# Optimization experiments

Hardware: AMD Instinct MI355X
Metric: run time of the kernel (lower is better)

## Reference

```python
"""One layer of a hybrid decoder trunk with parallel gated token mixers.

Per layer (pre-RMSNorm, plain residual adds):
  1. a = RMSNorm(h); ONE combined input projection a @ w_in whose columns are
     partitioned among the HGRN2 head group (q, forget logits, input, output
     gate), the NSA head group (q, three K/V pairs, per-head branch gates) and
     the two per-channel merge gates.
     Branch A: HGRN2 gated linear recurrence with state expansion (chunkwise).
     Branch B: native sparse attention (compressed / selected / sliding window)
     with ALiBi.
     Each branch is projected to D_MODEL, merged by sigmoid gates computed from
     a, then ONE output projection; residual add.
  2. RMSNorm -> 4-head cross-attention into 256 memory tokens; residual add.
  3. RMSNorm -> SwiGLU FFN; residual add.
Final RMSNorm.

Inputs: x (BATCH, SEQ, D_MODEL), mem (BATCH, 256, D_MODEL), per-layer weights
stacked along a leading DEPTH axis. Output: (BATCH, SEQ, D_MODEL).
"""
import jax, jax.numpy as jnp
from jax import lax
import numpy as np

D_MODEL = 1024
BATCH = 8
SEQ = 2048
DEPTH = 1

N_MEM = 256
H_RNN = 8
RNN_KDIM = 128
RNN_VDIM = 128
RNN_WIDTH = H_RNN * RNN_KDIM
RNN_VWIDTH = H_RNN * RNN_VDIM
RNN_CHUNK = 64
H_ATT = 16
ATT_HD = 64
G_KV = 4
HG = H_ATT // G_KV
ATT_WIDTH = H_ATT * ATT_HD
KV_WIDTH = G_KV * ATT_HD
CMP_LEN = 32
CMP_STRIDE = 16
CMP_HIDDEN = 128
SLC_LEN = 64
SLC_TOPK = 8
WINDOW = 512
Q_BLOCK = 64
FORCE_BONUS = 1.0e4
H_X = 4
X_HD = 128
D_FF = -(-8 * D_MODEL // (3 * 256)) * 256
SPLIT_SIZES = (RNN_WIDTH, RNN_WIDTH, RNN_VWIDTH, RNN_VWIDTH,
               ATT_WIDTH, 6 * KV_WIDTH, 3 * H_ATT, D_MODEL, D_MODEL)
IN_WIDTH = sum(SPLIT_SIZES)


def rms_norm(x, g, eps=1e-6):
    xf = x.astype(jnp.float32)
    y = xf * lax.rsqrt(jnp.mean(xf * xf, axis=-1, keepdims=True) + eps)
    return (y * g.astype(jnp.float32)).astype(x.dtype)


def masked_softmax(s, mask):
    """Softmax over the last axis in float32; fully masked rows give zeros."""
    s = jnp.where(mask, s.astype(jnp.float32), -jnp.inf)
    m = jnp.max(s, axis=-1, keepdims=True)
    m = jnp.where(jnp.isfinite(m), m, 0.0)
    p = jnp.exp(s - m)
    d = jnp.sum(p, axis=-1, keepdims=True)
    return p / jnp.where(d > 0, d, 1.0)


def alibi_slopes(n):
    return 2.0 ** (-8.0 * jnp.arange(1, n + 1, dtype=jnp.float32) / n)


def hgrn2(q, f_logit, inp, og, lb, g_norm):
    """HGRN2: S_t = diag(f_t) S_{t-1} + (1-f_t) i_t^T, o_t = S_t^T q_t, chunkwise.
    q, f_logit: [B,T,H*K]; inp, og: [B,T,H*V]; lb: [H*K]. Returns [B,T,H*V]."""
    B, T, _ = q.shape
    C = RNN_CHUNK
    N = T // C
    f32 = jnp.float32
    lbf = lb.astype(f32)
    f = lbf + (1.0 - lbf) * jax.nn.sigmoid(f_logit.astype(f32))
    k = 1.0 - f
    logf = jnp.log(f)
    qa = jax.nn.silu(q.astype(f32))

    def chunks(t, d):
        return t.reshape(B, N, C, H_RNN, d).transpose(0, 3, 1, 2, 4)

    qc, kc, lc = chunks(qa, RNN_KDIM), chunks(k, RNN_KDIM), chunks(logf, RNN_KDIM)
    vc = chunks(inp.astype(f32), RNN_VDIM)
    b = jnp.cumsum(lc, axis=3)
    b_last = b[:, :, :, -1:, :]
    q_dec = qc * jnp.exp(b)
    k_dec = kc * jnp.exp(-b)
    k_end = kc * jnp.exp(b_last - b)
    causal = jnp.tril(jnp.ones((C, C), dtype=bool))
    A = jnp.where(causal, jnp.einsum('bhnck,bhnsk->bhncs', q_dec, k_dec), 0.0)
    o_intra = jnp.einsum('bhncs,bhnsv->bhncv', A, vc)
    U = jnp.einsum('bhnsk,bhnsv->nbhkv', k_end, vc)
    decay = jnp.exp(b_last[:, :, :, 0, :]).transpose(2, 0, 1, 3)[..., None]

    def step(S, xs):
        dec, u = xs
        return dec * S + u, S

    S0 = jnp.zeros((B, H_RNN, RNN_KDIM, RNN_VDIM), f32)
    _, S_prev = lax.scan(step, S0, (decay, U))
    o_inter = jnp.einsum('bhnck,nbhkv->bhncv', q_dec, S_prev)
    o = (o_intra + o_inter).transpose(0, 2, 3, 1, 4)
    o = rms_norm(o, g_norm) * jax.nn.silu(og.astype(f32).reshape(B, N, C, H_RNN, RNN_VDIM))
    return o.reshape(B, T, RNN_VWIDTH).astype(q.dtype)


def nsa(q, kv, gate_logits, pe_ck, w_ck1, w_ck2, pe_cv, w_cv1, w_cv2):
    """Native sparse attention with ALiBi. q: [B,T,H*D]; kv: [B,T,6*G*D];
    gate_logits: [B,T,H*3]. Returns [B,T,H*D]."""
    B, T, _ = q.shape
    n_sel = min(SLC_TOPK, T // SLC_LEN)
    pos = jnp.arange(T)
    slopes = alibi_slopes(H_ATT).reshape(1, G_KV, HG, 1, 1)
    qh = q.reshape(B, T, G_KV, HG, ATT_HD).transpose(0, 2, 3, 1, 4) * (ATT_HD ** -0.5)
    k_c, v_c, k_s, v_s, k_w, v_w = [
        t.reshape(B, T, G_KV, ATT_HD).transpose(0, 2, 1, 3) for t in jnp.split(kv, 6, axis=-1)]

    Nc = (T - CMP_LEN) // CMP_STRIDE + 1
    starts = CMP_STRIDE * jnp.arange(Nc)
    blk_idx = starts[:, None] + jnp.arange(CMP_LEN)[None, :]

    def compress(t, pe, w1, w2):
        blocks = (t[:, :, blk_idx] + pe).reshape(B, G_KV, Nc, CMP_LEN * ATT_HD)
        return jax.nn.silu(blocks @ w1) @ w2

    kc = compress(k_c, pe_ck, w_ck1, w_ck2)
    vc = compress(v_c, pe_cv, w_cv1, w_cv2)
    centre = starts + (CMP_LEN - 1) / 2.0
    ends = starts + CMP_LEN - 1
    s_c = jnp.einsum('bghtd,bgnd->bghtn', qh, kc) - slopes * (pos[:, None] - centre[None, :])
    p_c = masked_softmax(s_c, ends[None, :] <= pos[:, None])
    o_cmp = jnp.einsum('bghtn,bgnd->bghtd', p_c.astype(vc.dtype), vc)

    Ns = T // SLC_LEN
    s_start = SLC_LEN * jnp.arange(Ns)
    overlap = ((starts[:, None] + CMP_LEN > s_start[None, :]) &
               (starts[:, None] < s_start[None, :] + SLC_LEN)).astype(jnp.float32)
    imp = jnp.einsum('bgtn,ns->bgts', jnp.sum(p_c, axis=2), overlap)
    cur = pos // SLC_LEN
    jb = jnp.arange(Ns)
    valid = s_start[None, :] <= pos[:, None]
    forced = (jb[None, :] == 0) | (jb[None, :] == cur[:, None]) | (jb[None, :] == cur[:, None] - 1)
    score = jnp.where(valid, imp + jnp.where(forced, FORCE_BONUS, 0.0), -jnp.inf)
    _, sel = lax.top_k(score, n_sel)

    nQ = T // Q_BLOCK
    q_blocks = qh.reshape(B, G_KV, HG, nQ, Q_BLOCK, ATT_HD).transpose(3, 0, 1, 2, 4, 5)
    blk_ids = jnp.arange(nQ)

    Kb = k_s.reshape(B, G_KV, Ns, SLC_LEN, ATT_HD)
    Vb = v_s.reshape(B, G_KV, Ns, SLC_LEN, ATT_HD)
    sel_blocks = sel.reshape(B, G_KV, nQ, Q_BLOCK, n_sel).transpose(2, 0, 1, 3, 4)
    bi = jnp.arange(B)[:, None, None, None]
    gi = jnp.arange(G_KV)[None, :, None, None]
    n_keys = n_sel * SLC_LEN

    def sel_attend(args):
        qb, ib, c = args
        kg = Kb[bi, gi, ib].reshape(B, G_KV, Q_BLOCK, n_keys, ATT_HD)
        vg = Vb[bi, gi, ib].reshape(B, G_KV, Q_BLOCK, n_keys, ATT_HD)
        k_pos = (ib[..., None] * SLC_LEN + jnp.arange(SLC_LEN)).reshape(B, G_KV, Q_BLOCK, n_keys)
        t_q = c * Q_BLOCK + jnp.arange(Q_BLOCK)
        dist = (t_q[None, None, :, None] - k_pos)[:, :, None]
        s = jnp.einsum('bghqd,bgqkd->bghqk', qb, kg) - slopes * dist
        p = masked_softmax(s, dist >= 0)
        return jnp.einsum('bghqk,bgqkd->bghqd', p.astype(vg.dtype), vg)

    o_slc = lax.map(sel_attend, (q_blocks, sel_blocks, blk_ids))

    KW = WINDOW + Q_BLOCK
    kw_pad = jnp.pad(k_w, ((0, 0), (0, 0), (WINDOW, 0), (0, 0)))
    vw_pad = jnp.pad(v_w, ((0, 0), (0, 0), (WINDOW, 0), (0, 0)))

    def win_attend(args):
        qb, c = args
        kb = lax.dynamic_slice_in_dim(kw_pad, c * Q_BLOCK, KW, axis=2)
        vb = lax.dynamic_slice_in_dim(vw_pad, c * Q_BLOCK, KW, axis=2)
        t_q = c * Q_BLOCK + jnp.arange(Q_BLOCK)
        k_pos = c * Q_BLOCK - WINDOW + jnp.arange(KW)
        dist = t_q[:, None] - k_pos[None, :]
        mask = (dist >= 0) & (dist < WINDOW) & (k_pos[None, :] >= 0)
        s = jnp.einsum('bghqd,bgkd->bghqk', qb, kb) - slopes * dist
        p = masked_softmax(s, mask)
        return jnp.einsum('bghqk,bgkd->bghqd', p.astype(vb.dtype), vb)

    o_win = lax.map(win_attend, (q_blocks, blk_ids))

    def unblock(o):
        return o.transpose(1, 2, 3, 0, 4, 5).reshape(B, G_KV, HG, T, ATT_HD)

    g = jax.nn.sigmoid(gate_logits.astype(jnp.float32)).reshape(B, T, G_KV, HG, 3)
    g = g.transpose(0, 2, 3, 1, 4).astype(q.dtype)
    o = (g[..., 0:1] * o_cmp + g[..., 1:2] * unblock(o_slc) + g[..., 2:3] * unblock(o_win))
    return o.transpose(0, 3, 1, 2, 4).reshape(B, T, ATT_WIDTH)


def cross_attention(a, memn, w_xq, w_xkv, w_xo):
    B, T, _ = a.shape
    M = memn.shape[1]
    q = (a @ w_xq).reshape(B, T, H_X, X_HD) * (X_HD ** -0.5)
    k, v = jnp.split(memn @ w_xkv, 2, axis=-1)
    k = k.reshape(B, M, H_X, X_HD)
    v = v.reshape(B, M, H_X, X_HD)
    p = jax.nn.softmax(jnp.einsum('bthd,bmhd->bhtm', q, k).astype(jnp.float32), axis=-1)
    o = jnp.einsum('bhtm,bmhd->bthd', p.astype(v.dtype), v).reshape(B, T, H_X * X_HD)
    return o @ w_xo


def setup_inputs(seed: int = 0) -> dict:
    key = jax.random.key(seed)
    ks = jax.random.split(key, 24)
    L = DEPTH
    f32 = jnp.float32

    def w(k, shape, fan_in):
        return jax.random.normal(k, shape, f32) * fan_in ** -0.5

    def gain(k, shape):
        return 1.0 + 0.02 * jax.random.normal(k, shape, f32)

    flat = CMP_LEN * ATT_HD
    return {
        "x": jax.random.normal(ks[0], (BATCH, SEQ, D_MODEL), f32),
        "mem": jax.random.normal(ks[1], (BATCH, N_MEM, D_MODEL), f32),
        "g_mix": gain(ks[2], (L, D_MODEL)),
        "w_in": w(ks[3], (L, D_MODEL, IN_WIDTH), D_MODEL),
        "lower_bounds": 0.1 * jax.random.normal(ks[4], (L + 1, RNN_WIDTH), f32),
        "g_rnn_out": gain(ks[5], (L, RNN_VDIM)),
        "pe_ck": 0.1 * jax.random.normal(ks[6], (L, CMP_LEN, ATT_HD), f32),
        "w_ck1": w(ks[7], (L, flat, CMP_HIDDEN), flat),
        "w_ck2": w(ks[8], (L, CMP_HIDDEN, ATT_HD), CMP_HIDDEN),
        "pe_cv": 0.1 * jax.random.normal(ks[9], (L, CMP_LEN, ATT_HD), f32),
        "w_cv1": w(ks[10], (L, flat, CMP_HIDDEN), flat),
        "w_cv2": w(ks[11], (L, CMP_HIDDEN, ATT_HD), CMP_HIDDEN),
        "w_proj_rnn": w(ks[12], (L, RNN_VWIDTH, D_MODEL), RNN_VWIDTH),
        "w_proj_att": w(ks[13], (L, ATT_WIDTH, D_MODEL), ATT_WIDTH),
        "w_out": w(ks[14], (L, D_MODEL, D_MODEL), D_MODEL),
        "g_xattn": gain(ks[15], (L, D_MODEL)),
        "g_mem": gain(ks[16], (L, D_MODEL)),
        "w_xq": w(ks[17], (L, D_MODEL, H_X * X_HD), D_MODEL),
        "w_xkv": w(ks[18], (L, D_MODEL, 2 * H_X * X_HD), D_MODEL),
        "w_xo": w(ks[19], (L, H_X * X_HD, D_MODEL), H_X * X_HD),
        "g_ffn": gain(ks[20], (L, D_MODEL)),
        "w_gate_up": w(ks[21], (L, D_MODEL, 2 * D_FF), D_MODEL),
        "w_down": w(ks[22], (L, D_FF, D_MODEL), D_FF),
        "g_final": gain(ks[23], (D_MODEL,)),
    }


def reference(x, mem, g_mix, w_in, lower_bounds, g_rnn_out, pe_ck, w_ck1, w_ck2,
              pe_cv, w_cv1, w_cv2, w_proj_rnn, w_proj_att, w_out, g_xattn, g_mem,
              w_xq, w_xkv, w_xo, g_ffn, w_gate_up, w_down, g_final):
    split_points = np.cumsum(SPLIT_SIZES)[:-1].tolist()
    lbs = jnp.cumsum(jax.nn.softmax(lower_bounds.astype(jnp.float32), axis=0), axis=0)
    h = x
    for l in range(DEPTH):
        a = rms_norm(h, g_mix[l])
        q_r, f_r, i_r, og_r, q_a, kv_a, gate_a, mg_r, mg_a = jnp.split(a @ w_in[l], split_points, axis=-1)
        y_r = hgrn2(q_r, f_r, i_r, og_r, lbs[l], g_rnn_out[l])
        y_a = nsa(q_a, kv_a, gate_a, pe_ck[l], w_ck1[l], w_ck2[l], pe_cv[l], w_cv1[l], w_cv2[l])
        merged = (jax.nn.sigmoid(mg_r) * (y_r @ w_proj_rnn[l]) +
                  jax.nn.sigmoid(mg_a) * (y_a @ w_proj_att[l]))
        h = h + merged @ w_out[l]
        h = h + cross_attention(rms_norm(h, g_xattn[l]), rms_norm(mem, g_mem[l]),
                                w_xq[l], w_xkv[l], w_xo[l])
        gt, up = jnp.split(rms_norm(h, g_ffn[l]) @ w_gate_up[l], 2, axis=-1)
        h = h + (jax.nn.silu(gt) * up) @ w_down[l]
    return rms_norm(h, g_final)
```

## Files before the change

kernel.hip:

```cpp
#include <hip/hip_runtime.h>
#include <cstdio>
#include <cstdint>
namespace pg8 {
#define PG8_LAS __attribute__((address_space(3)))
typedef unsigned short bf16_t;
typedef short bf16x8 __attribute__((ext_vector_type(8)));
typedef float f32x4 __attribute__((ext_vector_type(4)));
typedef unsigned u32x4 __attribute__((ext_vector_type(4)));
constexpr int BM = 256, BK = 64, HALF = 128, HTB = HALF * BK * 2  , STAGE_BYTES = 8 * HTB, NXCD = 8, WGM = 8;

__host__ __device__ __forceinline__ int lds_byte(int r, int c) { const int st = (r >> 4) * 2 + (c >> 5), rr = r & 15, cc = c & 31, ob = rr * 64 + cc * 2; return st * 1024 + (ob ^ (((ob >> 9) & 1) << 5)); }
__host__ __device__ __forceinline__ void stage_rc(int b, int& R, int& C) { const int st = b / 1024, sb = b % 1024, swz = sb ^ (((sb >> 9) & 1) << 5); R = (st >> 1) * 16 + swz / 64; C = (st & 1) * 32 + (swz % 64) / 2; }
__host__ __device__ __forceinline__ int perm32(int rho) { const int n = rho >> 4, i = rho & 15; return 8 * (i >> 2) + 4 * n + (i & 3); }

struct Unit { int pm, pn; };
struct Gemm { const bf16_t* A; const bf16_t* Bt; int M, N, K; };

struct StaticOrder {
    int nM, nN, nwg, G, c;
    __host__ __device__ void init(int M, int N, int G_, int c_) { nM = M / BM; nN = N / BM; nwg = nM * nN; G = G_; c = c_; }
    __host__ __device__ bool next(int i, Unit& u) const {
        const long L = (long)i * G + c; if (L >= nwg) return false;
        int wgid = (int)L; { const int q = nwg / NXCD, r = nwg % NXCD, xcd = wgid % NXCD, off = wgid / NXCD; wgid = (xcd < r ? xcd * (q + 1) : r * (q + 1) + (xcd - r) * q) + off; }
        const int nig = WGM * nN, gid = wgid / nig, fm = gid * WGM, gsz = (nM - fm) < WGM ? (nM - fm) : WGM;
        u.pm = fm + ((wgid % nig) % gsz); u.pn = (wgid % nig) / gsz; return true;
    }
    __device__ __forceinline__ void a_ready(const Unit&) const {}
    __device__ __forceinline__ void done(const Unit&) const {}
};

__device__ __forceinline__ unsigned cvt_pk_bf16(float lo, float hi) { unsigned r; asm volatile("v_cvt_pk_bf16_f32 %0, %1, %2" : "=v"(r) : "v"(lo), "v"(hi)); return r; }
typedef float f32x2 __attribute__((ext_vector_type(2)));
__device__ __forceinline__ f32x2 gelu_pk(f32x2 v) {
    const f32x2 av = __builtin_elementwise_abs(v), d = av * 0.2316418882f + 1.0f;
    f32x2 t; t.x = __builtin_amdgcn_rcpf(d.x); t.y = __builtin_amdgcn_rcpf(d.y);
    f32x2 q = t * 0.5307027145f + (-0.7265760135f); q = q * t + 0.7107068705f; q = q * t + (-0.142248368f); q = q * t + 0.127414796f; q = q * t;
    const f32x2 s = (v * v) * (-0.72134752044f);
    f32x2 e; e.x = __builtin_amdgcn_exp2f(s.x); e.y = __builtin_amdgcn_exp2f(s.y);
    const f32x2 m = v * (q * e), r = v - m;
    f32x2 o; o.x = v.x < 0.f ? m.x : r.x; o.y = v.y < 0.f ? m.y : r.y; return o;
}

template <int ACT  > struct EpiBf16 {
    static constexpr bool PERM = true, AFTER_DRAIN = false; static_assert(ACT == 0 || ACT == 1, "EpiBf16: ACT is 0 (none) or 1 (gelu_pk)");
    bf16_t* O; int ldc; const float* bias; int split_cols; size_t split_stride; float scale0;
    __device__ __forceinline__ void operator()(const f32x4 (&acc)[2][2][4][2], const Unit& u, int wr, int wc, int fr, int fq) const {
        const int row0 = u.pm * BM + wr * 64 + fr; int colt = u.pn * BM; bf16_t* base = O;
        float sc = 1.f; if (split_cols) { const int t = colt / split_cols; base += (size_t)t * split_stride; colt -= t * split_cols; if (t == 0) sc = scale0; }
        const int col0 = colt + wc * 32 + 8 * fq, bcol0 = u.pn * BM + wc * 32 + 8 * fq;
        f32x4 bv[2][2];
#pragma unroll
        for (int bj = 0; bj < 2; ++bj)
#pragma unroll
            for (int n = 0; n < 2; ++n) bv[bj][n] = bias ? *(const f32x4*)(bias + bcol0 + bj * HALF + 4 * n) : (f32x4){0.f, 0.f, 0.f, 0.f};
#pragma unroll
        for (int ai = 0; ai < 2; ++ai)
#pragma unroll
            for (int m = 0; m < 4; ++m) { bf16_t* rowp = base + (size_t)(row0 + ai * HALF + m * 16) * ldc + col0;
#pragma unroll
                for (int bj = 0; bj < 2; ++bj) { f32x4 v0 = acc[ai][bj][m][0] + bv[bj][0], v1 = acc[ai][bj][m][1] + bv[bj][1];
                    if (ACT == 1) { f32x2 a = gelu_pk((f32x2){v0[0], v0[1]}), b = gelu_pk((f32x2){v0[2], v0[3]}), c = gelu_pk((f32x2){v1[0], v1[1]}), d = gelu_pk((f32x2){v1[2], v1[3]});
                        v0 = (f32x4){a.x, a.y, b.x, b.y}; v1 = (f32x4){c.x, c.y, d.x, d.y}; }
                    v0 = v0 * sc; v1 = v1 * sc; u32x4 w; w.x = cvt_pk_bf16(v0[0], v0[1]); w.y = cvt_pk_bf16(v0[2], v0[3]); w.z = cvt_pk_bf16(v1[0], v1[1]); w.w = cvt_pk_bf16(v1[2], v1[3]);
                    *(u32x4*)(rowp + bj * HALF) = w; } }
    }
};
template <class Epi, class Sched, bool ALIGN_EPI = false, bool SP2 = false>
__device__ __forceinline__ void gemm_phase(PG8_LAS unsigned char* lds, const Gemm g, const Sched& S, const Epi& E) {
    const int tid = threadIdx.x, wid = __builtin_amdgcn_readfirstlane(tid >> 6), lane = tid & 63, wr = wid >> 2, wc = wid & 3, fr = lane & 15, fq = lane >> 4;
    const int K = g.K, nt = K / BK;
    unsigned voffA[2], voffB[2];
#pragma unroll
    for (int i = 0; i < 2; ++i) { int R, C; stage_rc(tid * 16 + i * 8192, R, C); const int Rb = Epi::PERM ? ((R & ~31) + perm32(R & 31)) : R;
        voffA[i] = (unsigned)(R * K + C) * 2u; voffB[i] = (unsigned)(Rb * K + C) * 2u; }
    const size_t kstep = (size_t)(BK * 2);
    const size_t hstep = (size_t)HALF * K * 2;
    const size_t tstep = 2 * hstep;
    const unsigned ldsw = (unsigned)wid * 1024u;
    const int aoff = lds_byte(wr * 64 + fr, fq * 8), boff = lds_byte(wc * 32 + fr, fq * 8);
#define PG8_SA(b, h) (((b) * 2 + (h)) * HTB)
#define PG8_SB(b, h) ((4 + (b) * 2 + (h)) * HTB)
#define PG8_STAGE(bufoff, gbase, voff) do { _Pragma("unroll") for (int _i = 0; _i < 2; ++_i) \
        __builtin_amdgcn_global_load_lds((const unsigned*)((const char*)(gbase) + (voff)[_i]), (PG8_LAS unsigned*)(lds + (bufoff) + ldsw + _i * 8192), 16, 0, 0); } while (0)
#define PG8_LDA(dst, b, h) do { _Pragma("unroll") for (int m = 0; m < 4; ++m) _Pragma("unroll") for (int k = 0; k < 2; ++k) dst[m][k] = *(const PG8_LAS bf16x8*)(lds + PG8_SA(b, h) + aoff + m * 2048 + k * 1024); } while (0)
#define PG8_LDB(dst, b, h) do { _Pragma("unroll") for (int n = 0; n < 2; ++n) _Pragma("unroll") for (int k = 0; k < 2; ++k) dst[n][k] = *(const PG8_LAS bf16x8*)(lds + PG8_SB(b, h) + boff + n * 2048 + k * 1024); } while (0)
#define PG8_MMA(ai, bj, At, Bt) do { __builtin_amdgcn_s_setprio(1); _Pragma("unroll") for (int m = 0; m < 4; ++m) _Pragma("unroll") for (int n = 0; n < 2; ++n) _Pragma("unroll") for (int k = 0; k < 2; ++k) \
        acc[ai][bj][m][n] = __builtin_amdgcn_mfma_f32_16x16x32_bf16(Bt[n][k], At[m][k], acc[ai][bj][m][n], 0, 0, 0); __builtin_amdgcn_s_setprio(0); } while (0)
#define PG8_WAIT_V(n) asm volatile("s_waitcnt vmcnt(" #n ")" ::: "memory")
#define PG8_WAIT_L(n) asm volatile("s_waitcnt lgkmcnt(" #n ")" ::: "memory")
#define PG8_BAR __builtin_amdgcn_s_barrier()
#define PG8_SCHED __builtin_amdgcn_sched_barrier(0)
    Unit cur, nxt; int ui = 0;
    if (!S.next(0, cur)) return;
    f32x4 acc[2][2][4][2];
#pragma unroll
    for (int a = 0; a < 2; ++a)
#pragma unroll
        for (int b = 0; b < 2; ++b)
#pragma unroll
            for (int m = 0; m < 4; ++m)
#pragma unroll
                for (int n = 0; n < 2; ++n) acc[a][b][m][n] = (f32x4){0.f, 0.f, 0.f, 0.f};
    bf16x8 At[4][2], B0[2][2], B1[2][2];
    const char* cA = (const char*)g.A + (size_t)cur.pm * tstep; const char* cB = (const char*)g.Bt + (size_t)cur.pn * tstep;
    S.a_ready(cur);
    if constexpr (SP2) {
        PG8_STAGE(PG8_SB(0, 0), cB, voffB); PG8_STAGE(PG8_SB(0, 1), cB + hstep, voffB); PG8_STAGE(PG8_SA(0, 0), cA, voffA); PG8_STAGE(PG8_SA(0, 1), cA + hstep, voffA);
        if (wr == 1) PG8_BAR;
        PG8_WAIT_V(2); PG8_BAR;
        PG8_STAGE(PG8_SB(1, 0), cB + kstep, voffB); PG8_STAGE(PG8_SA(1, 0), cA + kstep, voffA); PG8_STAGE(PG8_SB(1, 1), cB + hstep + kstep, voffB);
        PG8_WAIT_V(6); PG8_BAR;
    } else {
        PG8_STAGE(PG8_SB(0, 0), cB, voffB); PG8_STAGE(PG8_SA(0, 0), cA, voffA); PG8_STAGE(PG8_SB(0, 1), cB + hstep, voffB); PG8_STAGE(PG8_SA(0, 1), cA + hstep, voffA);
        if (wr == 1) PG8_BAR;
        PG8_WAIT_V(4); PG8_BAR;
        PG8_STAGE(PG8_SB(1, 0), cB + kstep, voffB); PG8_STAGE(PG8_SA(1, 0), cA + kstep, voffA); PG8_STAGE(PG8_SB(1, 1), cB + hstep + kstep, voffB);
        PG8_WAIT_V(6); PG8_BAR;
    }
    for (;;) {
        const bool has_next = S.next(ui + 1, nxt);
        const char* nA = has_next ? (const char*)g.A + (size_t)nxt.pm * tstep : cA; const char* nB = has_next ? (const char*)g.Bt + (size_t)nxt.pn * tstep : cB;
        for (int t = 0; t < nt; t += 2) {
            const bool last = (t == nt - 2);
            const char* a1 = cA + (size_t)(t + 1) * kstep;
            const char* a2 = last ? nA : cA + (size_t)(t + 2) * kstep; const char* b2 = last ? nB : cB + (size_t)(t + 2) * kstep;
            const char* a3 = a2 + kstep; const char* b3 = b2 + kstep;
            if (last && has_next) S.a_ready(nxt);
            if constexpr (SP2) {
            PG8_LDB(B0, 0, 0); PG8_LDB(B1, 0, 1); PG8_SCHED; PG8_LDA(At, 0, 0); PG8_STAGE(PG8_SA(1, 1), a1 + hstep, voffA);
            PG8_WAIT_V(8); PG8_WAIT_L(0); PG8_BAR; PG8_MMA(0, 0, At, B0); PG8_MMA(0, 1, At, B1); PG8_BAR; PG8_SCHED;
            PG8_LDA(At, 0, 1); PG8_STAGE(PG8_SB(0, 0), b2, voffB); PG8_STAGE(PG8_SB(0, 1), b2 + hstep, voffB); PG8_STAGE(PG8_SA(0, 0), a2, voffA);
            PG8_WAIT_V(8); PG8_WAIT_L(0); PG8_BAR; PG8_MMA(1, 0, At, B0); PG8_MMA(1, 1, At, B1); PG8_BAR; PG8_SCHED;
            PG8_LDB(B0, 1, 0); PG8_LDB(B1, 1, 1); PG8_SCHED; PG8_LDA(At, 1, 0); PG8_STAGE(PG8_SA(0, 1), a2 + hstep, voffA);
            PG8_WAIT_V(8); PG8_WAIT_L(0); PG8_BAR; PG8_MMA(0, 0, At, B0); PG8_MMA(0, 1, At, B1); PG8_BAR; PG8_SCHED;
            PG8_LDA(At, 1, 1); PG8_STAGE(PG8_SB(1, 0), b3, voffB); PG8_STAGE(PG8_SB(1, 1), b3 + hstep, voffB); PG8_STAGE(PG8_SA(1, 0), a3, voffA);
            PG8_WAIT_V(8); PG8_WAIT_L(0); PG8_BAR; PG8_MMA(1, 0, At, B0); PG8_MMA(1, 1, At, B1); PG8_BAR; PG8_SCHED;
            } else {
            PG8_LDB(B0, 0, 0); PG8_SCHED; PG8_LDA(At, 0, 0); PG8_STAGE(PG8_SA(1, 1), a1 + hstep, voffA);
            PG8_WAIT_L(8); PG8_BAR; PG8_WAIT_L(0); PG8_MMA(0, 0, At, B0); PG8_BAR; PG8_SCHED;
            PG8_LDB(B1, 0, 1); PG8_STAGE(PG8_SB(0, 0), b2, voffB);
            PG8_BAR; PG8_WAIT_L(0); PG8_MMA(0, 1, At, B1); PG8_BAR;
            PG8_LDA(At, 0, 1); PG8_STAGE(PG8_SA(0, 0), a2, voffA);
            PG8_BAR; PG8_WAIT_L(0); PG8_MMA(1, 0, At, B0); PG8_BAR; PG8_SCHED;
            PG8_STAGE(PG8_SB(0, 1), b2 + hstep, voffB);
            PG8_WAIT_V(6); PG8_BAR; PG8_MMA(1, 1, At, B1); PG8_BAR;
            PG8_LDB(B0, 1, 0); PG8_SCHED; PG8_LDA(At, 1, 0); PG8_STAGE(PG8_SA(0, 1), a2 + hstep, voffA);
            PG8_WAIT_L(8); PG8_BAR; PG8_WAIT_L(0); PG8_MMA(0, 0, At, B0); PG8_BAR; PG8_SCHED;
            PG8_LDB(B1, 1, 1); PG8_STAGE(PG8_SB(1, 0), b3, voffB);
            PG8_BAR; PG8_WAIT_L(0); PG8_MMA(0, 1, At, B1); PG8_BAR;
            PG8_LDA(At, 1, 1); PG8_STAGE(PG8_SA(1, 0), a3, voffA);
            PG8_BAR; PG8_WAIT_L(0); PG8_MMA(1, 0, At, B0); PG8_BAR; PG8_SCHED;
            PG8_STAGE(PG8_SB(1, 1), b3 + hstep, voffB);
            PG8_WAIT_V(6); PG8_BAR; PG8_MMA(1, 1, At, B1); PG8_BAR;
            }
        }
        if constexpr (ALIGN_EPI) { if (wr == 0) PG8_BAR; }
        if constexpr (!Epi::AFTER_DRAIN) { E(acc, cur, wr, wc, fr, fq); S.done(cur); }
        if (!has_next) break;
#pragma unroll
        for (int a = 0; a < 2; ++a)
#pragma unroll
            for (int b = 0; b < 2; ++b)
#pragma unroll
                for (int m = 0; m < 4; ++m)
#pragma unroll
                    for (int n = 0; n < 2; ++n) acc[a][b][m][n] = (f32x4){0.f, 0.f, 0.f, 0.f};
        cur = nxt; cA = nA; cB = nB; ++ui;
        if constexpr (ALIGN_EPI) { if (wr == 1) PG8_BAR; }
    }
    PG8_WAIT_V(0);
    if constexpr (!ALIGN_EPI) { if (wr == 0) PG8_BAR; }
    PG8_BAR;
    if constexpr (Epi::AFTER_DRAIN) { E.fused(acc, cur, wr, wc, fr, fq, lds, wid, lane); S.done(cur); }
#undef PG8_SA
#undef PG8_SB
#undef PG8_STAGE
#undef PG8_LDA
#undef PG8_LDB
#undef PG8_MMA
#undef PG8_WAIT_V
#undef PG8_WAIT_L
#undef PG8_BAR
#undef PG8_SCHED
}
}

#define GAS __attribute__((address_space(1)))
#define LAS __attribute__((address_space(3)))
typedef unsigned short bf16;
typedef unsigned v4u __attribute__((ext_vector_type(4)));
typedef unsigned v2u __attribute__((ext_vector_type(2)));
typedef float f32x4 __attribute__((ext_vector_type(4)));
typedef float f32x16 __attribute__((ext_vector_type(16)));
typedef short bf16x8 __attribute__((ext_vector_type(8)));
typedef short s16x4 __attribute__((ext_vector_type(4)));
typedef _Float16 half_t;

constexpr int NWAVES = 8, NTHREADS = 512;
constexpr int M = 16384, D = 1024, T = 2048, NB = 8, NMEM = 256, DFF = 2816, INW = 8752;
constexpr float EPS = 1e-6f;
constexpr float LOG2E = 1.4426950408889634f;
constexpr float QSCALE = 0.125f * LOG2E;
constexpr float XSCALE = 0.08838834764831845f * LOG2E;

constexpr size_t MiB = 1u << 20;
constexpr size_t WS_CTL = 0, CTL_ZERO_BYTES = 1 * MiB;
constexpr size_t CTL_SS1 = 256 * 1024, CTL_SS2 = 320 * 1024, CTL_SS3 = 384 * 1024;
constexpr int CW_BAR = 4096;
constexpr size_t WS_LB = 1 * MiB;
constexpr size_t WS_WIN = 2 * MiB;
constexpr size_t WS_WPR = 20 * MiB, WS_WPA = 22 * MiB, WS_WOUT = 24 * MiB, WS_WXQ = 26 * MiB, WS_WXKV = 27 * MiB, WS_WXO = 29 * MiB;
constexpr size_t WS_WC1K = 30 * MiB, WS_WC1V = 30 * MiB + 512 * 1024;
constexpr size_t WS_KC = 31 * MiB, WS_VC = 31 * MiB + 512 * 1024;
constexpr size_t WS_KVM = 32 * MiB;
constexpr size_t WS_GATES = 36 * MiB;
constexpr size_t WS_MEMN = 38 * MiB;
constexpr size_t WS_A = 42 * MiB;
constexpr size_t WS_QA = 74 * MiB;
constexpr size_t WS_LOGF = 106 * MiB;
constexpr size_t WS_WGU = 106 * MiB, WS_WDN = 117 * MiB;
constexpr size_t WS_I = 138 * MiB;
constexpr size_t WS_MERGED = 138 * MiB, WS_QX = 138 * MiB, WS_OX = 154 * MiB;
constexpr size_t WS_QATT = 170 * MiB;
constexpr size_t WS_KV = 202 * MiB;
constexpr size_t WS_ACT = 138 * MiB;
constexpr size_t WS_END = 250 * MiB;
static_assert(WS_ACT + (size_t)M * DFF * 2 <= WS_END && WS_WDN + (size_t)1024 * DFF * 2 <= WS_I, "ws map");

constexpr int RING_BYTES = 131072;
constexpr int MISC_OFF = RING_BYTES + 320;
constexpr int LDS_BYTES = 147456;

#define RLX_AGENT __ATOMIC_RELAXED, __HIP_MEMORY_SCOPE_AGENT
__device__ __forceinline__ unsigned f2bf(float f) { unsigned u = __builtin_bit_cast(unsigned, f); return (u + 0x7fffu + ((u >> 16) & 1u)) >> 16; }
__device__ __forceinline__ unsigned pk2(float lo, float hi) { return f2bf(lo) | (f2bf(hi) << 16); }
__device__ __forceinline__ float bf2f(unsigned short b) { return __builtin_bit_cast(float, (unsigned)b << 16); }
__device__ __forceinline__ float bflo(unsigned w) { return __builtin_bit_cast(float, w << 16); }
__device__ __forceinline__ float bfhi(unsigned w) { return __builtin_bit_cast(float, w & 0xffff0000u); }
__device__ __forceinline__ float fast_exp(float x) { return __builtin_amdgcn_exp2f(x * LOG2E); }
__device__ __forceinline__ float fast_rcp(float x) { return __builtin_amdgcn_rcpf(x); }
__device__ __forceinline__ float sigm(float x) { return fast_rcp(1.0f + fast_exp(-x)); }
__device__ __forceinline__ float silu(float x) { return x * sigm(x); }
__device__ __forceinline__ float wave_sum(float v) {
#pragma unroll
    for (int o = 1; o < 64; o <<= 1) v += __shfl_xor(v, o);
    return v;
}
__device__ __forceinline__ float wave_max(float v) {
#pragma unroll
    for (int o = 1; o < 64; o <<= 1) v = fmaxf(v, __shfl_xor(v, o));
    return v;
}
#define XB_TMO      128
#define XB_XCNT(j)  (256  + 64 * (j))
#define XB_XSUB(j)  (1280 + 64 * (j))
#define XB_XGEN(j)  (2304 + 64 * (j))
#define XB_TOP      3328
#define XB_TOPGEN   3392
#define XCD_BAR_WORDS 3456
#define XB_SPIN_CAP (1u << 18)

__device__ __forceinline__ unsigned xb_ld(unsigned* p)              { return __hip_atomic_load(p, __ATOMIC_RELAXED, __HIP_MEMORY_SCOPE_AGENT); }
__device__ __forceinline__ unsigned xb_add(unsigned* p, unsigned v) { return __hip_atomic_fetch_add(p, v, __ATOMIC_RELAXED, __HIP_MEMORY_SCOPE_AGENT); }
__device__ __forceinline__ unsigned xb_xcc_id() { return (unsigned)__builtin_amdgcn_s_getreg((3 << 11) | 20) & 0xFu; }
#define XB_SPIN(cond, bar) do { unsigned _sp = 0; while (cond) { __builtin_amdgcn_s_sleep(1); \
    if ((++_sp & 255u) == 0u) { if (xb_ld(&(bar)[XB_TMO])) break; if (_sp > XB_SPIN_CAP) { atomicAdd(&(bar)[XB_TMO], 1u); break; } } } } while (0)

struct XcdBarrier {
    unsigned* bar; unsigned x;
    volatile LAS unsigned* st;
};

__device__ __forceinline__ XcdBarrier xcd_barrier_post(unsigned* bar, volatile LAS unsigned* st) {
    XcdBarrier b; b.bar = bar; b.x = xb_xcc_id(); b.st = st;
    if (threadIdx.x == 0) (void)xb_add(&bar[XB_XCNT(b.x)], 1u);
    return b;
}
__device__ __forceinline__ void xcd_barrier_complete(unsigned* bar, unsigned x, unsigned& nloc, unsigned& nx) {
    const unsigned G = gridDim.x * gridDim.y * gridDim.z;
    unsigned sum, cnt, mine, sp = 0u;
    for (;;) {
        sum = 0u; cnt = 0u; mine = 0u;
#pragma unroll
        for (unsigned j = 0; j < 16; ++j) { const unsigned c = xb_ld(&bar[XB_XCNT(j)]); sum += c; cnt += (c > 0u) ? 1u : 0u; mine = (j == x) ? c : mine; }
        if (sum == G) break;
        __builtin_amdgcn_s_sleep(1);
        if ((++sp & 255u) == 0u) { if (xb_ld(&bar[XB_TMO])) break; if (sp > XB_SPIN_CAP) { atomicAdd(&bar[XB_TMO], 1u); break; } }
    }
    nloc = mine > 0u ? mine : 1u; nx = cnt > 0u ? cnt : 1u;
}

__device__ __forceinline__ void xcd_barrier(const XcdBarrier& b) {
    asm volatile("s_waitcnt vmcnt(0)" ::: "memory");
    __syncthreads();
    if (threadIdx.x == 0) {
        unsigned* bar = b.bar;
        __builtin_amdgcn_s_waitcnt(0);
        unsigned nloc = b.st[0], nx = b.st[1];
        if (nloc == 0u) { xcd_barrier_complete(bar, b.x, nloc, nx); b.st[0] = nloc; b.st[1] = nx; }
        const unsigned old = xb_add(&bar[XB_XSUB(b.x)], 1u);
        const unsigned gen = old / nloc;
        if (old + 1u == (gen + 1u) * nloc) {
            __builtin_amdgcn_fence(__ATOMIC_RELEASE, "agent");
            asm volatile("s_waitcnt vmcnt(0)" ::: "memory");
            const unsigned og = xb_add(&bar[XB_TOP], 1u);
            const unsigned tg = og / nx;
            if (og + 1u == (tg + 1u) * nx) xb_add(&bar[XB_TOPGEN], 1u);
            else XB_SPIN(xb_ld(&bar[XB_TOPGEN]) == tg, bar);
            __builtin_amdgcn_fence(__ATOMIC_ACQUIRE, "agent");
            xb_add(&bar[XB_XGEN(b.x)], 1u);
            asm volatile("s_waitcnt vmcnt(0)" ::: "memory");
        } else {
            XB_SPIN(xb_ld(&bar[XB_XGEN(b.x)]) == gen, bar);
            __builtin_amdgcn_fence(__ATOMIC_ACQUIRE, "agent");
            asm volatile("s_waitcnt vmcnt(0)" ::: "memory");
        }
    }
    __syncthreads();
}

namespace epi {
using pg8::Unit; using pg8::HALF; using pg8::BM;
typedef pg8::f32x4 f4; typedef pg8::u32x4 u4;
__device__ __forceinline__ u4 pack8(f4 a, f4 b) { u4 w; w.x = pk2(a[0], a[1]); w.y = pk2(a[2], a[3]); w.z = pk2(b[0], b[1]); w.w = pk2(b[2], b[3]); return w; }
__device__ __forceinline__ void unpack8(u4 w, f4& a, f4& b) { a = (f4){bflo(w.x), bfhi(w.x), bflo(w.y), bfhi(w.y)}; b = (f4){bflo(w.z), bfhi(w.z), bflo(w.w), bfhi(w.w)}; }
__device__ __forceinline__ f4 map_sigm(f4 v) { return (f4){sigm(v[0]), sigm(v[1]), sigm(v[2]), sigm(v[3])}; }
__device__ __forceinline__ f4 map_silu(f4 v) { return (f4){silu(v[0]), silu(v[1]), silu(v[2]), silu(v[3])}; }

struct EpiInProj {
    static constexpr bool PERM = true, AFTER_DRAIN = false;
    unsigned char* ws; unsigned char* dout; int tile0;
    __device__ __forceinline__ void operator()(const f4 (&acc)[2][2][4][2], const Unit& u, int wr, int wc, int fr, int fq) const {
        const int ct = tile0 + u.pn;
        int kind, ldc, colt; unsigned short* base;
        if (ct < 4) { kind = 0; base = (unsigned short*)(ws + WS_QA); ldc = 1024; colt = ct * 256; }
        else if (ct < 8) { kind = 1; base = (unsigned short*)(ws + WS_LOGF); ldc = 1024; colt = (ct - 4) * 256; }
        else if (ct < 12) { kind = 2; base = (unsigned short*)(ws + WS_I); ldc = 1024; colt = (ct - 8) * 256; }
        else if (ct < 16) { kind = 3; base = (unsigned short*)(ws + WS_QATT); ldc = 1024; colt = (ct - 12) * 256; }
        else if (ct < 22) { kind = 2; base = (unsigned short*)(ws + WS_KV); ldc = 1536; colt = (ct - 16) * 256; }
        else if (ct < 26) { kind = 4; base = (unsigned short*)(dout); ldc = 1024; colt = (ct - 22) * 256; }
        else if (ct < 30) { kind = 4; base = (unsigned short*)(dout + 32 * MiB); ldc = 1024; colt = (ct - 26) * 256; }
        else if (ct == 30) { kind = 5; base = (unsigned short*)(ws + WS_GATES); ldc = 64; colt = 0; }
        else { kind = 6; base = (unsigned short*)(ws + WS_QA); ldc = 1024; colt = (ct - 31) * 256; }
        const int row0 = u.pm * BM + wr * 64 + fr;
        const int col0 = colt + wc * 32 + 8 * fq;
        f4 lbv[2][2];
        if (kind == 1) {
            const float* lb = (const float*)(ws + WS_LB);
#pragma unroll
            for (int bj = 0; bj < 2; ++bj)
#pragma unroll
                for (int n = 0; n < 2; ++n) lbv[bj][n] = *(const f4*)(lb + col0 + bj * HALF + 4 * n);
        }
        if (kind == 5 && wc >= 2) return;
#pragma unroll
        for (int ai = 0; ai < 2; ++ai)
#pragma unroll
            for (int m = 0; m < 4; ++m) {
                unsigned short* rowp = base + (size_t)(row0 + ai * HALF + m * 16) * ldc + col0;
#pragma unroll
                for (int bj = 0; bj < 2; ++bj) {
                    if (kind == 5 && bj == 1) continue;
                    f4 v0 = acc[ai][bj][m][0], v1 = acc[ai][bj][m][1];
                    u4 w;
                    if (kind == 1) {
                        typedef _Float16 h2 __attribute__((ext_vector_type(2)));
                        float r[8];
#pragma unroll
                        for (int e = 0; e < 4; ++e) { const float l0 = lbv[bj][0][e], l1 = lbv[bj][1][e];
                            r[e] = __log2f(l0 + (1.0f - l0) * sigm(v0[e])); r[4 + e] = __log2f(l1 + (1.0f - l1) * sigm(v1[e])); }
                        h2 a = {(_Float16)r[0], (_Float16)r[1]}, b = {(_Float16)r[2], (_Float16)r[3]}, c = {(_Float16)r[4], (_Float16)r[5]}, d = {(_Float16)r[6], (_Float16)r[7]};
                        w.x = __builtin_bit_cast(unsigned, a); w.y = __builtin_bit_cast(unsigned, b); w.z = __builtin_bit_cast(unsigned, c); w.w = __builtin_bit_cast(unsigned, d);
                    } else {
                        if (kind == 0) { v0 = map_silu(v0); v1 = map_silu(v1); }
                        else if (kind == 3) { v0 = v0 * QSCALE; v1 = v1 * QSCALE; }
                        else if (kind == 4 || kind == 5) { v0 = map_sigm(v0); v1 = map_sigm(v1); }
                        else if (kind == 6) { f4 o0, o1; unpack8(*(const u4*)(rowp + bj * HALF), o0, o1); v0 = map_silu(v0) * o0; v1 = map_silu(v1) * o1; }
                        w = pack8(v0, v1);
                    }
                    *(u4*)(rowp + bj * HALF) = w;
                }
            }
    }
};

struct EpiGateMul {
    static constexpr bool PERM = true, AFTER_DRAIN = false;
    const unsigned short* gate; unsigned short* out; int addprev;
    __device__ __forceinline__ void operator()(const f4 (&acc)[2][2][4][2], const Unit& u, int wr, int wc, int fr, int fq) const {
        const int row0 = u.pm * BM + wr * 64 + fr, col0 = u.pn * BM + wc * 32 + 8 * fq;
#pragma unroll
        for (int ai = 0; ai < 2; ++ai)
#pragma unroll
            for (int m = 0; m < 4; ++m) {
                const size_t off = (size_t)(row0 + ai * HALF + m * 16) * 1024 + col0;
#pragma unroll
                for (int bj = 0; bj < 2; ++bj) {
                    f4 g0, g1; unpack8(*(const u4*)(gate + off + bj * HALF), g0, g1);
                    f4 v0 = acc[ai][bj][m][0] * g0, v1 = acc[ai][bj][m][1] * g1;
                    if (addprev) { f4 p0, p1; unpack8(*(const u4*)(out + off + bj * HALF), p0, p1); v0 = v0 + p0; v1 = v1 + p1; }
                    *(u4*)(out + off + bj * HALF) = pack8(v0, v1);
                }
            }
    }
};

struct EpiRowScale {
    static constexpr bool PERM = true, AFTER_DRAIN = false;
    const float* ss; unsigned short* out; int ldc; float scale;
    __device__ __forceinline__ void operator()(const f4 (&acc)[2][2][4][2], const Unit& u, int wr, int wc, int fr, int fq) const {
        const int row0 = u.pm * BM + wr * 64 + fr, col0 = u.pn * BM + wc * 32 + 8 * fq;
#pragma unroll
        for (int ai = 0; ai < 2; ++ai)
#pragma unroll
            for (int m = 0; m < 4; ++m) {
                const int row = row0 + ai * HALF + m * 16;
                const float rs = __builtin_amdgcn_rsqf(ss[row] * (1.0f / 1024.0f) + EPS) * scale;
#pragma unroll
                for (int bj = 0; bj < 2; ++bj)
                    *(u4*)(out + (size_t)row * ldc + col0 + bj * HALF) = pack8(acc[ai][bj][m][0] * rs, acc[ai][bj][m][1] * rs);
            }
    }
};

struct EpiStore {
    static constexpr bool PERM = true, AFTER_DRAIN = false;
    unsigned short* out; int ldc;
    __device__ __forceinline__ void operator()(const f4 (&acc)[2][2][4][2], const Unit& u, int wr, int wc, int fr, int fq) const {
        const int row0 = u.pm * BM + wr * 64 + fr, col0 = u.pn * BM + wc * 32 + 8 * fq;
#pragma unroll
        for (int ai = 0; ai < 2; ++ai)
#pragma unroll
            for (int m = 0; m < 4; ++m)
#pragma unroll
                for (int bj = 0; bj < 2; ++bj)
                    *(u4*)(out + (size_t)(row0 + ai * HALF + m * 16) * ldc + col0 + bj * HALF) = pack8(acc[ai][bj][m][0], acc[ai][bj][m][1]);
    }
};

struct EpiSwiglu {
    static constexpr bool PERM = true, AFTER_DRAIN = false;
    const float* ss; unsigned short* out;
    __device__ __forceinline__ void operator()(const f4 (&acc)[2][2][4][2], const Unit& u, int wr, int wc, int fr, int fq) const {
        const int row0 = u.pm * BM + wr * 64 + fr, col0 = u.pn * HALF + wc * 32 + 8 * fq;
#pragma unroll
        for (int ai = 0; ai < 2; ++ai)
#pragma unroll
            for (int m = 0; m < 4; ++m) {
                const int row = row0 + ai * HALF + m * 16;
                const float rs = __builtin_amdgcn_rsqf(ss[row] * (1.0f / 1024.0f) + EPS);
                const f4 g0 = acc[ai][0][m][0] * rs, g1 = acc[ai][0][m][1] * rs, u0 = acc[ai][1][m][0] * rs, u1 = acc[ai][1][m][1] * rs;
                *(u4*)(out + (size_t)row * DFF + col0) = pack8(map_silu(g0) * u0, map_silu(g1) * u1);
            }
    }
};

struct EpiResid {
    static constexpr bool PERM = false, AFTER_DRAIN = false;
    const float* base; float* hout; const float* g; unsigned short* hg; float* ssq;
    __device__ __forceinline__ void operator()(const f4 (&acc)[2][2][4][2], const Unit& u, int wr, int wc, int fr, int fq) const {
        const int row0 = u.pm * BM + wr * 64 + fr, col0 = u.pn * BM + wc * 32 + 4 * fq;
        f4 gv[2][2];
#pragma unroll
        for (int bj = 0; bj < 2; ++bj)
#pragma unroll
            for (int n = 0; n < 2; ++n) gv[bj][n] = hg ? *(const f4*)(g + col0 + bj * HALF + n * 16) : (f4){0.f, 0.f, 0.f, 0.f};
#pragma unroll
        for (int ai = 0; ai < 2; ++ai)
#pragma unroll
            for (int m = 0; m < 4; ++m) {
                const int row = row0 + ai * HALF + m * 16;
                const size_t off = (size_t)row * 1024 + col0;
                float s = 0.f;
#pragma unroll
                for (int bj = 0; bj < 2; ++bj)
#pragma unroll
                    for (int n = 0; n < 2; ++n) {
                        const f4 h = *(const f4*)(base + off + bj * HALF + n * 16) + acc[ai][bj][m][n];
                        *(f4*)(hout + off + bj * HALF + n * 16) = h;
                        s += (h[0] * h[0] + h[1] * h[1]) + (h[2] * h[2] + h[3] * h[3]);
                        if (hg) { const f4 q = h * gv[bj][n]; v2u w; w.x = pk2(q[0], q[1]); w.y = pk2(q[2], q[3]); *(v2u*)(hg + off + bj * HALF + n * 16) = w; }
                    }
                s += __shfl_xor(s, 16); s += __shfl_xor(s, 32);
                if (fq == 0) unsafeAtomicAdd(ssq + row, s);
            }
    }
};
}

struct Frame {
    LAS unsigned char* lds;
    int tid, lane, wave, vcu, G;
    unsigned char* ws; unsigned char* dout;
};

__device__ __forceinline__ void transpose_item(const float* W, int ldw, int K, int c0, int ncols, bf16* WT, LAS float* scr, int kb, int nb, int lane) {
    const int k0 = 64 * kb, n0 = 32 * nb;
#pragma unroll 8
    for (int i = 0; i < 32; ++i) { const int kk = 2 * i + (lane >> 5); const int n = n0 + (lane & 31);
        scr[kk * 33 + (lane & 31)] = (n < ncols) ? W[(size_t)(k0 + kk) * ldw + c0 + n] : 0.f; }
    asm volatile("s_waitcnt lgkmcnt(0)" ::: "memory");
    const int c = lane & 7;
#pragma unroll
    for (int j = 0; j < 4; ++j) { const int n = (lane >> 3) + 8 * j; const LAS float* s = scr + (8 * c) * 33 + n;
        v4u o; o.x = pk2(s[0 * 33], s[1 * 33]); o.y = pk2(s[2 * 33], s[3 * 33]); o.z = pk2(s[4 * 33], s[5 * 33]); o.w = pk2(s[6 * 33], s[7 * 33]);
        if (n0 + n < ncols) *(GAS v4u*)(WT + (size_t)(n0 + n) * K + k0 + 8 * c) = o; }
    asm volatile("s_waitcnt lgkmcnt(0)" ::: "memory");
}
__device__ __forceinline__ void transpose_job(Frame& F, const float* W, int ldw, int K, int c0, int ncols, bf16* WT, int dst0, int mode, int& cursor) {
    LAS float* scr = (LAS float*)(F.lds + F.wave * 16384);
    const int nblk = (ncols + 31) / 32, nitems = (K / 64) * nblk;
    const int gw = F.vcu * NWAVES + F.wave, NGW = F.G * NWAVES;
    int first = (gw - cursor) % NGW; if (first < 0) first += NGW;
    for (int it = first; it < nitems; it += NGW) {
        const int kb = it / nblk, nb = it % nblk;
        const int n0 = 32 * nb;
        const int drow = (mode == 0) ? (dst0 + n0) : (256 * (n0 / 128) + dst0 + (n0 % 128));
        transpose_item(W, ldw, K, c0 + n0, ncols - n0, WT + (size_t)drow * K, scr, kb, 0, F.lane);
    }
    cursor = (cursor + nitems) % NGW;
}
__device__ __forceinline__ void rms_row_to_bf16(const float* xrow, const float* g, bf16* orow, int lane) {
    const GAS f32x4* xr = (const GAS f32x4*)xrow + lane;
    const GAS f32x4* gr = (const GAS f32x4*)g + lane;
    f32x4 v[4]; float s = 0.f;
#pragma unroll
    for (int j = 0; j < 4; ++j) { v[j] = xr[64 * j]; s += (v[j].x * v[j].x + v[j].y * v[j].y) + (v[j].z * v[j].z + v[j].w * v[j].w); }
    const float r = __builtin_amdgcn_rsqf(wave_sum(s) * (1.f / 1024.f) + EPS);
    GAS unsigned long long* o8 = (GAS unsigned long long*)orow + lane;
#pragma unroll
    for (int j = 0; j < 4; ++j) { const f32x4 gg = gr[64 * j];
        o8[64 * j] = (unsigned long long)pk2(v[j].x * r * gg.x, v[j].y * r * gg.y) | ((unsigned long long)pk2(v[j].z * r * gg.z, v[j].w * r * gg.w) << 32); }
}

__device__ __forceinline__ void hgrn_naive(Frame& F, const float* g_norm) {
    bf16* QA = (bf16*)(F.ws + WS_QA); const half_t* LOGF = (const half_t*)(F.ws + WS_LOGF); const bf16* IB = (const bf16*)(F.ws + WS_I);
    LAS float* red = (LAS float*)F.lds;
    LAS float* red2 = red + 512;
    const int v = F.tid & 127, kg = F.tid >> 7;
    for (int unit = F.vcu; unit < 64; unit += F.G) {
        const int b = unit >> 3, h = unit & 7;
        float S[32];
#pragma unroll
        for (int j = 0; j < 32; ++j) S[j] = 0.f;
        const float gn = g_norm[v];
        for (int t = 0; t < T; ++t) {
            const size_t rowo = (size_t)(b * T + t) * 1024 + h * 128;
            const float iv = bf2f(IB[rowo + v]);
            float part = 0.f;
#pragma unroll
            for (int j8 = 0; j8 < 4; ++j8) {
                const v4u qw = *(const v4u*)(QA + rowo + kg * 32 + j8 * 8);
                const v4u lw = *(const v4u*)(LOGF + rowo + kg * 32 + j8 * 8);
                const unsigned qq[4] = {qw.x, qw.y, qw.z, qw.w}, ll[4] = {lw.x, lw.y, lw.z, lw.w};
#pragma unroll
                for (int e = 0; e < 4; ++e) {
                    typedef _Float16 h2 __attribute__((ext_vector_type(2)));
                    const h2 lh = __builtin_bit_cast(h2, ll[e]);
                    const float f0 = __builtin_amdgcn_exp2f((float)lh[0]), f1 = __builtin_amdgcn_exp2f((float)lh[1]);
                    const int j = j8 * 8 + 2 * e;
                    S[j] = f0 * S[j] + (1.0f - f0) * iv; part += S[j] * bflo(qq[e]);
                    S[j + 1] = f1 * S[j + 1] + (1.0f - f1) * iv; part += S[j + 1] * bfhi(qq[e]);
                }
            }
            red[kg * 128 + v] = part;
            __syncthreads();
            float o = 0.f;
            if (F.tid < 128) { o = (red[v] + red[128 + v]) + (red[256 + v] + red[384 + v]); const float ss = wave_sum(o * o); if (F.lane == 0) red2[F.wave] = ss; }
            __syncthreads();
            if (F.tid < 128) { const float r = __builtin_amdgcn_rsqf((red2[0] + red2[1]) * (1.0f / 128.0f) + EPS); QA[rowo + v] = (bf16)f2bf(o * r * gn); }
        }
        __syncthreads();
    }
}

__device__ __forceinline__ void compress_naive(Frame& F, const float* pe_k, const float* w1k, const float* w2k, const float* pe_v, const float* w1v, const float* w2v) {
    const bf16* KV = (const bf16*)(F.ws + WS_KV);
    LAS float* xs = (LAS float*)F.lds;
    LAS float* red = xs + 2048;
    LAS float* hs = red + 512;
    const int tid = F.tid;
    for (int it = F.vcu; it < NB * 4 * 127 * 2; it += F.G) {
        const int which = it & 1; int r = it >> 1; const int n = r % 127; r /= 127; const int g = r & 3, b = r >> 2;
        const float* pe = which ? pe_v : pe_k; const float* w1 = which ? w1v : w1k; const float* w2 = which ? w2v : w2k;
        for (int i = tid; i < 2048; i += NTHREADS) { const int l = i >> 6, d = i & 63;
            xs[i] = bf2f(KV[(size_t)(b * T + 16 * n + l) * 1536 + which * 256 + g * 64 + d]) + pe[i]; }
        __syncthreads();
        { const int j = tid & 127, part = tid >> 7; float a = 0.f;
          for (int i = part * 512; i < part * 512 + 512; ++i) a += xs[i] * w1[(size_t)i * 128 + j];
          red[part * 128 + j] = a; }
        __syncthreads();
        if (tid < 128) hs[tid] = silu((red[tid] + red[128 + tid]) + (red[256 + tid] + red[384 + tid]));
        __syncthreads();
        if (tid < 64) { float o = 0.f; for (int j = 0; j < 128; ++j) o += hs[j] * w2[j * 64 + tid];
            bf16* dst = (bf16*)(F.ws + (which ? WS_VC : WS_KC)); dst[((size_t)(b * 4 + g) * 128 + n) * 64 + tid] = (bf16)f2bf(o); }
        __syncthreads();
    }
}

__device__ __forceinline__ float dot64_bf(const LAS float* qs, const bf16* kr) {
    float d = 0.f;
#pragma unroll
    for (int k8 = 0; k8 < 8; ++k8) { const v4u w = *(const v4u*)(kr + k8 * 8);
        d += qs[k8 * 8] * bflo(w.x) + qs[k8 * 8 + 1] * bfhi(w.x) + qs[k8 * 8 + 2] * bflo(w.y) + qs[k8 * 8 + 3] * bfhi(w.y)
           + qs[k8 * 8 + 4] * bflo(w.z) + qs[k8 * 8 + 5] * bfhi(w.z) + qs[k8 * 8 + 6] * bflo(w.w) + qs[k8 * 8 + 7] * bfhi(w.w); }
    return d;
}
__device__ __forceinline__ void nsa_naive(Frame& F) {
    bf16* QATT = (bf16*)(F.ws + WS_QATT); const bf16* KV = (const bf16*)(F.ws + WS_KV); const bf16* KC = (const bf16*)(F.ws + WS_KC); const bf16* VC = (const bf16*)(F.ws + WS_VC);
    const bf16* GATES = (const bf16*)(F.ws + WS_GATES);
    const int sub = F.tid >> 8, w = (F.tid >> 6) & 3, lane = F.lane;
    LAS float* base = (LAS float*)(F.lds + sub * 16384);
    LAS float* q_s = base;
    LAS float* p_s = base + 256;
    LAS float* pc_s = base + 256 + 2048;
    LAS float* imp_s = pc_s + 512;
    LAS int* sel_s = (LAS int*)(imp_s + 32);
    for (int it0 = F.vcu * 2; it0 < NB * T * 4; it0 += F.G * 2) {
        const int it = it0 + sub; const int g = it & 3, t = (it >> 2) & (T - 1), b = it >> 13;
        const int h = g * 4 + w;
        const float slope2 = __builtin_amdgcn_exp2f(-0.5f * (float)(h + 1)) * LOG2E;
        const size_t row = (size_t)(b * T + t);
        q_s[w * 64 + lane] = bf2f(QATT[row * 1024 + h * 64 + lane]);
        __syncthreads();
        float s0 = -INFINITY, s1 = -INFINITY;
        { const int n0 = lane, n1 = lane + 64; const bf16* kcb = KC + (size_t)(b * 4 + g) * 128 * 64;
          if (16 * n0 + 31 <= t) s0 = dot64_bf(q_s + w * 64, kcb + n0 * 64) - slope2 * ((float)t - (16.0f * n0 + 15.5f));
          if (n1 < 127 && 16 * n1 + 31 <= t) s1 = dot64_bf(q_s + w * 64, kcb + n1 * 64) - slope2 * ((float)t - (16.0f * n1 + 15.5f)); }
        float mm = wave_max(fmaxf(s0, s1));
        if (!(mm > -INFINITY)) mm = 0.f;
        float p0 = __builtin_amdgcn_exp2f(s0 - mm), p1 = __builtin_amdgcn_exp2f(s1 - mm);
        float dsum = wave_sum(p0 + p1);
        if (!(dsum > 0.f)) dsum = 1.f;
        p0 /= dsum; p1 /= dsum;
        pc_s[w * 128 + lane] = p0; pc_s[w * 128 + 64 + lane] = p1;
        __syncthreads();
        float o_cmp = 0.f;
        { const bf16* vcb = VC + (size_t)(b * 4 + g) * 128 * 64;
          for (int n = 0; n < 127; ++n) o_cmp += pc_s[w * 128 + n] * bf2f(vcb[n * 64 + lane]); }
        if ((F.tid & 255) < 32) { const int s = F.tid & 255; float im = 0.f;
            for (int n = 4 * s - 1; n <= 4 * s + 3; ++n) if (n >= 0 && n < 127) im += ((pc_s[n] + pc_s[128 + n]) + pc_s[256 + n]) + pc_s[384 + n];
            imp_s[s] = im; }
        __syncthreads();
        if ((F.tid & 255) == 0) { const int cur = t >> 6; unsigned used = 0u; int cnt = 0;
            for (int i = 0; i < 8; ++i) { float best = -INFINITY; int bi = -1;
                for (int s = 0; s < 32; ++s) { if ((used >> s) & 1u) continue; if (64 * s > t) continue;
                    const float sc = imp_s[s] + ((s == 0 || s == cur || s == cur - 1) ? 1.0e4f : 0.0f); if (sc > best) { best = sc; bi = s; } }
                if (bi >= 0) used |= 1u << bi;
                sel_s[i] = bi; } }
        __syncthreads();
        float o_slc = 0.f;
        { float mx = -INFINITY;
          for (int i = 0; i < 8; ++i) { const int sb = sel_s[i]; const int kp = 64 * sb + lane; float sc = -INFINITY;
              if (sb >= 0 && kp <= t) sc = dot64_bf(q_s + w * 64, KV + (size_t)(b * T + kp) * 1536 + 512 + g * 64) - slope2 * (float)(t - kp);
              p_s[w * 512 + i * 64 + lane] = sc; mx = fmaxf(mx, sc); }
          mx = wave_max(mx);
          float sum = 0.f;
          for (int i = 0; i < 8; ++i) { const float e = __builtin_amdgcn_exp2f(p_s[w * 512 + i * 64 + lane] - mx); p_s[w * 512 + i * 64 + lane] = e; sum += e; }
          sum = wave_sum(sum);
          __syncthreads();
          for (int i = 0; i < 8; ++i) { const int sb = sel_s[i]; if (sb < 0) continue;
              const bf16* vb = KV + (size_t)(b * T + 64 * sb) * 1536 + 768 + g * 64 + lane;
              for (int kk = 0; kk < 64; ++kk) o_slc += p_s[w * 512 + i * 64 + kk] * bf2f(vb[(size_t)kk * 1536]); }
          o_slc /= sum; }
        __syncthreads();
        float o_win = 0.f;
        { float mx = -INFINITY;
          for (int i = 0; i < 8; ++i) { const int kp = t - 511 + i * 64 + lane; float sc = -INFINITY;
              if (kp >= 0) sc = dot64_bf(q_s + w * 64, KV + (size_t)(b * T + kp) * 1536 + 1024 + g * 64) - slope2 * (float)(t - kp);
              p_s[w * 512 + i * 64 + lane] = sc; mx = fmaxf(mx, sc); }
          mx = wave_max(mx);
          float sum = 0.f;
          for (int i = 0; i < 8; ++i) { const float e = __builtin_amdgcn_exp2f(p_s[w * 512 + i * 64 + lane] - mx); p_s[w * 512 + i * 64 + lane] = e; sum += e; }
          sum = wave_sum(sum);
          __syncthreads();
          for (int i = 0; i < 512; ++i) { const int kp = t - 511 + i; if (kp >= 0) o_win += p_s[w * 512 + i] * bf2f(KV[(size_t)(b * T + kp) * 1536 + 1280 + g * 64 + lane]); }
          o_win /= sum; }
        const float g0 = bf2f(GATES[row * 64 + h * 3 + 0]), g1 = bf2f(GATES[row * 64 + h * 3 + 1]), g2 = bf2f(GATES[row * 64 + h * 3 + 2]);
        QATT[row * 1024 + h * 64 + lane] = (bf16)f2bf(g0 * o_cmp + g1 * o_slc + g2 * o_win);
        __syncthreads();
    }
}

__device__ __forceinline__ void xattn_naive(Frame& F) {
    const bf16* QX = (const bf16*)(F.ws + WS_QX); const bf16* KVM = (const bf16*)(F.ws + WS_KVM); bf16* OX = (bf16*)(F.ws + WS_OX);
    const int sub = F.tid >> 8, t8 = F.tid & 255, lane = F.lane, w = (F.tid >> 6) & 3;
    LAS float* base = (LAS float*)(F.lds + sub * 4096);
    LAS float* q_s = base; LAS float* p_s = base + 128; LAS float* red = base + 384;
    for (int it0 = F.vcu * 2; it0 < NB * T * 4; it0 += F.G * 2) {
        const int it = it0 + sub; const int h = it & 3, t = (it >> 2) & (T - 1), b = it >> 13;
        const size_t row = (size_t)(b * T + t);
        if (t8 < 128) q_s[t8] = bf2f(QX[row * 512 + h * 128 + t8]);
        __syncthreads();
        const bf16* kr = KVM + (size_t)(b * NMEM + t8) * 1024 + h * 128;
        const float s = dot64_bf(q_s, kr) + dot64_bf(q_s + 64, kr + 64);
        float mx = wave_max(s);
        if (lane == 0) red[w] = mx;
        __syncthreads();
        mx = fmaxf(fmaxf(red[0], red[1]), fmaxf(red[2], red[3]));
        __syncthreads();
        const float e = __builtin_amdgcn_exp2f(s - mx);
        p_s[t8] = e;
        float sum = wave_sum(e);
        if (lane == 0) red[w] = sum;
        __syncthreads();
        sum = (red[0] + red[1]) + (red[2] + red[3]);
        if (t8 < 128) { float acc = 0.f;
            for (int mmi = 0; mmi < 256; ++mmi) acc += p_s[mmi] * bf2f(KVM[(size_t)(b * NMEM + mmi) * 1024 + 512 + h * 128 + t8]);
            OX[row * 512 + h * 128 + t8] = (bf16)f2bf(acc / sum); }
        __syncthreads();
    }
}

namespace nsa {
constexpr int KS = 72, VS = 96;
constexpr int KT_BYTES = 64 * KS * 2, VT_BYTES = 64 * VS * 2;
constexpr int L_K = 0, L_V = 2 * KT_BYTES, L_IMP = L_V + 2 * VT_BYTES, L_SEL = L_IMP + 64 * 33 * 4, L_UNI = L_SEL + 256, L_END = L_UNI + 16;
constexpr float NEG = -1.0e30f;
typedef short v4i16_t __attribute__((ext_vector_type(4)));

__device__ __forceinline__ int crow(int r, int hi) { return (r & 3) + 8 * (r >> 2) + 4 * hi; }
__device__ __forceinline__ float xhalf_max(float m) { auto rr = __builtin_amdgcn_permlane32_swap(__float_as_uint(m), __float_as_uint(m), false, false); return fmaxf(__uint_as_float(rr[0]), __uint_as_float(rr[1])); }
__device__ __forceinline__ float xhalf_sum(float m) { auto rr = __builtin_amdgcn_permlane32_swap(__float_as_uint(m), __float_as_uint(m), false, false); return __uint_as_float(rr[0]) + __uint_as_float(rr[1]); }

struct TileRegs { v4u k, v; };
__device__ __forceinline__ TileRegs load_tile(const bf16* Kg, const bf16* Vg, int ld, int tid) {
    const int row = tid >> 3, ch = tid & 7; TileRegs r;
    r.k = *(const v4u*)(Kg + (size_t)row * ld + ch * 8); r.v = *(const v4u*)(Vg + (size_t)row * ld + ch * 8); return r;
}
__device__ __forceinline__ void store_tile(LAS unsigned char* lds, int buf, const TileRegs& r, int tid) {
    const int row = tid >> 3, ch = tid & 7;
    *(LAS v4u*)(lds + L_K + buf * KT_BYTES + (row * KS + ch * 8) * 2) = r.k;
    *(LAS v4u*)(lds + L_V + buf * VT_BYTES + (row * VS + ch * 8) * 2) = r.v;
}
__device__ __forceinline__ void qk_tile(f32x16& p0, f32x16& p1, const LAS unsigned char* Kt, const bf16x8 (&qf)[4], int r32, int hi, float i0, float i1) {
#pragma unroll
    for (int r = 0; r < 16; ++r) { p0[r] = i0; p1[r] = i1; }
#pragma unroll
    for (int ks = 0; ks < 4; ++ks) {
        const bf16x8 a0 = *(const LAS bf16x8*)(Kt + (r32 * KS + 16 * ks + 8 * hi) * 2);
        const bf16x8 a1 = *(const LAS bf16x8*)(Kt + ((32 + r32) * KS + 16 * ks + 8 * hi) * 2);
        p0 = __builtin_amdgcn_mfma_f32_32x32x16_bf16(a0, qf[ks], p0, 0, 0, 0);
        p1 = __builtin_amdgcn_mfma_f32_32x32x16_bf16(a1, qf[ks], p1, 0, 0, 0);
    }
}
__device__ __forceinline__ bf16x8 pack_p(const f32x16& p, int s) {
    v4u w; w.x = pk2(p[8 * s + 0], p[8 * s + 1]); w.y = pk2(p[8 * s + 2], p[8 * s + 3]); w.z = pk2(p[8 * s + 4], p[8 * s + 5]); w.w = pk2(p[8 * s + 6], p[8 * s + 7]);
    return __builtin_bit_cast(bf16x8, w);
}
__device__ __forceinline__ s16x4 tr_read(const LAS unsigned char* p) { return __builtin_bit_cast(s16x4, __builtin_amdgcn_ds_read_tr16_b64_v4i16((LAS v4i16_t*)p)); }
template <int NDB>
__device__ __forceinline__ void pv_tile(f32x16 (&o)[NDB], const LAS unsigned char* Vt, int vstride, const f32x16& p0, const f32x16& p1, int lane) {
    const int hi = lane >> 5, i16 = lane & 15, g1 = (lane >> 4) & 1;
    const LAS unsigned char* vb = Vt + ((4 * hi + (i16 >> 2)) * vstride + 16 * g1 + 4 * (i16 & 3)) * 2;
#pragma unroll
    for (int half = 0; half < 2; ++half)
#pragma unroll
        for (int s = 0; s < 2; ++s) {
            const bf16x8 pf = pack_p(half ? p1 : p0, s);
#pragma unroll
            for (int db = 0; db < NDB; ++db) {
                const LAS unsigned char* a = vb + ((32 * half + 16 * s) * vstride + 32 * db) * 2;
                const s16x4 lo = tr_read(a), hi4 = tr_read(a + 8 * vstride * 2);
                const bf16x8 vf = (bf16x8){lo[0], lo[1], lo[2], lo[3], hi4[0], hi4[1], hi4[2], hi4[3]};
                o[db] = __builtin_amdgcn_mfma_f32_32x32x16_bf16(vf, pf, o[db], 0, 0, 0);
            }
        }
}
__device__ __forceinline__ void softmax_step(f32x16& p0, f32x16& p1, float& m, float& l, f32x16 (&o)[2]) {
    float a = fmaxf(p0[0], p1[0]);
#pragma unroll
    for (int r = 1; r < 16; ++r) a = fmaxf(a, fmaxf(p0[r], p1[r]));
    a = xhalf_max(a);
    const float mn = fmaxf(m, a), alpha = __builtin_amdgcn_exp2f(m - mn);
    float s = 0.f;
#pragma unroll
    for (int r = 0; r < 16; ++r) { p0[r] = __builtin_amdgcn_exp2f(p0[r] - mn); p1[r] = __builtin_amdgcn_exp2f(p1[r] - mn); s += p0[r] + p1[r]; }
    s = xhalf_sum(s);
    l = l * alpha + s; m = mn;
#pragma unroll
    for (int r = 0; r < 16; ++r) { o[0][r] *= alpha; o[1][r] *= alpha; }
}

__device__ __forceinline__ void unit(Frame& F, int b, int g, int qb) {
    LAS unsigned char* lds = F.lds;
    const int tid = F.tid, lane = F.lane, w = F.wave, hg = w >> 1, qh = w & 1, r32 = lane & 31, hi = lane >> 5;
    const int h = g * 4 + hg, qq = qh * 32 + r32, t = 64 * qb + qq;
    const size_t row = (size_t)b * T + t;
    bf16* QATT = (bf16*)(F.ws + WS_QATT); const bf16* KV = (const bf16*)(F.ws + WS_KV);
    const float slope2 = __builtin_amdgcn_exp2f(-0.5f * (float)(h + 1)) * LOG2E;
    bf16x8 qf[4];
#pragma unroll
    for (int ks = 0; ks < 4; ++ks) qf[ks] = *(const bf16x8*)(QATT + row * 1024 + h * 64 + 16 * ks + 8 * hi);
    const float sl4h = slope2 * (float)(4 * hi);
    const bf16* GATES = (const bf16*)(F.ws + WS_GATES);
    const float g0 = bf2f(GATES[row * 64 + h * 3 + 0]), g1 = bf2f(GATES[row * 64 + h * 3 + 1]), g2 = bf2f(GATES[row * 64 + h * 3 + 2]);
    LAS float* impL = (LAS float*)(lds + L_IMP);
    for (int i = tid; i < 64 * 33; i += NTHREADS) impL[i] = 0.f;
    f32x16 y[2];
    {
        const int ntile = (qb >= 16) ? 2 : 1;
        const bf16* KC = (const bf16*)(F.ws + WS_KC) + (size_t)(b * 4 + g) * 128 * 64; const bf16* VC = (const bf16*)(F.ws + WS_VC) + (size_t)(b * 4 + g) * 128 * 64;
        for (int tau = 0; tau < ntile; ++tau) { const TileRegs tr = load_tile(KC + tau * 64 * 64, VC + tau * 64 * 64, 64, tid); store_tile(lds, tau, tr, tid); }
        __syncthreads();
        const float cj = slope2 * ((float)t - 15.5f);
        const float sl16 = 16.0f * slope2;
        float m = NEG, l = 0.f;
        for (int tau = 0; tau < ntile; ++tau) {
            f32x16 p0, p1; const float b0 = 16.0f * sl4h + (float)(1024 * tau) * slope2 - cj;
            qk_tile(p0, p1, lds + L_K + tau * KT_BYTES, qf, r32, hi, b0, b0 + 512.0f * slope2);
            float a = NEG;
#pragma unroll
            for (int r = 0; r < 16; ++r) { const int n0 = 64 * tau + crow(r, hi), n1 = n0 + 32;
                p0[r] = (16 * n0 + 31 <= t) ? fmaf(sl16, (float)crow(r, 0), p0[r]) : NEG;
                p1[r] = (16 * n1 + 31 <= t) ? fmaf(sl16, (float)crow(r, 0), p1[r]) : NEG;
                a = fmaxf(a, fmaxf(p0[r], p1[r])); }
            a = xhalf_max(a);
            const float mn = fmaxf(m, a); float sacc = 0.f;
#pragma unroll
            for (int r = 0; r < 16; ++r) { const int n0 = 64 * tau + crow(r, hi), n1 = n0 + 32;
                sacc += ((16 * n0 + 31 <= t) ? __builtin_amdgcn_exp2f(p0[r] - mn) : 0.f) + ((16 * n1 + 31 <= t) ? __builtin_amdgcn_exp2f(p1[r] - mn) : 0.f); }
            l = l * __builtin_amdgcn_exp2f(m - mn) + xhalf_sum(sacc); m = mn;
        }
        const float inv = (l > 0.f) ? 1.0f / l : 0.f;
        f32x16 o[2];
#pragma unroll
        for (int r = 0; r < 16; ++r) { o[0][r] = 0.f; o[1][r] = 0.f; }
        for (int tau = 0; tau < ntile; ++tau) {
            f32x16 p0, p1; const float b0 = 16.0f * sl4h + (float)(1024 * tau) * slope2 - cj;
            qk_tile(p0, p1, lds + L_K + tau * KT_BYTES, qf, r32, hi, b0, b0 + 512.0f * slope2);
#pragma unroll
            for (int r = 0; r < 16; ++r) { const int n0 = 64 * tau + crow(r, hi), n1 = n0 + 32;
                p0[r] = (16 * n0 + 31 <= t) ? __builtin_amdgcn_exp2f(fmaf(sl16, (float)crow(r, 0), p0[r]) - m) * inv : 0.f;
                p1[r] = (16 * n1 + 31 <= t) ? __builtin_amdgcn_exp2f(fmaf(sl16, (float)crow(r, 0), p1[r]) - m) * inv : 0.f; }
#pragma unroll
            for (int i = 0; i < 4; ++i) {
                const int s0 = 16 * tau + 2 * i + hi, s1 = s0 + 8;
                __hip_atomic_fetch_add(&impL[qq * 33 + s0], (p0[4 * i] + p0[4 * i + 1]) + (p0[4 * i + 2] + p0[4 * i + 3]), __ATOMIC_RELAXED, __HIP_MEMORY_SCOPE_WORKGROUP);
                __hip_atomic_fetch_add(&impL[qq * 33 + s0 + 1], p0[4 * i + 3], __ATOMIC_RELAXED, __HIP_MEMORY_SCOPE_WORKGROUP);
                __hip_atomic_fetch_add(&impL[qq * 33 + s1], (p1[4 * i] + p1[4 * i + 1]) + (p1[4 * i + 2] + p1[4 * i + 3]), __ATOMIC_RELAXED, __HIP_MEMORY_SCOPE_WORKGROUP);
                if (s1 + 1 < 32) __hip_atomic_fetch_add(&impL[qq * 33 + s1 + 1], p1[4 * i + 3], __ATOMIC_RELAXED, __HIP_MEMORY_SCOPE_WORKGROUP);
            }
            pv_tile<2>(o, lds + L_V + tau * VT_BYTES, VS, p0, p1, lane);
        }
#pragma unroll
        for (int r = 0; r < 16; ++r) { y[0][r] = o[0][r] * g0; y[1][r] = o[1][r] * g0; }
    }
    __syncthreads();
    if (w == 0) {
        unsigned mask;
        if (qb <= 7) mask = (2u << qb) - 1u;
        else {
            float iv[32];
#pragma unroll
            for (int s = 0; s < 32; ++s) iv[s] = impL[lane * 33 + s];
            mask = 1u | (1u << qb) | (1u << (qb - 1));
#pragma unroll 1
            for (int pick = 0; pick < 5; ++pick) { float best = -1.0f; int bi = 1;
#pragma unroll
                for (int s = 1; s < 31; ++s) { const bool ok = (s <= qb - 2) && !((mask >> s) & 1u) && (iv[s] > best); best = ok ? iv[s] : best; bi = ok ? s : bi; }
                mask |= 1u << bi; }
        }
        ((LAS unsigned*)(lds + L_SEL))[lane] = mask;
        unsigned un = mask;
#pragma unroll
        for (int o = 1; o < 64; o <<= 1) un |= (unsigned)__shfl_xor((int)un, o);
        if (lane == 0) *(LAS unsigned*)(lds + L_UNI) = un;
    }
    __syncthreads();
    const unsigned selm = ((const LAS unsigned*)(lds + L_SEL))[qq];
    const unsigned uni = *(const LAS unsigned*)(lds + L_UNI);
    {
        float m = NEG, l = 0.f; f32x16 o[2];
#pragma unroll
        for (int r = 0; r < 16; ++r) { o[0][r] = 0.f; o[1][r] = 0.f; }
        const bf16* Kb = KV + (size_t)b * T * 1536 + 512 + g * 64; const bf16* Vb = KV + (size_t)b * T * 1536 + 768 + g * 64;
        unsigned rem = uni; int j = __builtin_ctz(rem); rem &= rem - 1u; int buf = 0;
        { const TileRegs tr = load_tile(Kb + (size_t)(64 * j) * 1536, Vb + (size_t)(64 * j) * 1536, 1536, tid); store_tile(lds, 0, tr, tid); }
        __syncthreads();
        for (;;) {
            const bool has_next = rem != 0u; int jn = 0; TileRegs tr;
            if (has_next) { jn = __builtin_ctz(rem); rem &= rem - 1u; tr = load_tile(Kb + (size_t)(64 * jn) * 1536, Vb + (size_t)(64 * jn) * 1536, 1536, tid); }
            const float b0 = sl4h - slope2 * (float)(t - 64 * j);
            f32x16 p0, p1; qk_tile(p0, p1, lds + L_K + buf * KT_BYTES, qf, r32, hi, b0, b0 + 32.0f * slope2);
            const bool sel = (selm >> j) & 1u;
            if (j == qb) {
#pragma unroll
                for (int r = 0; r < 16; ++r) { const int kk = crow(r, hi);
                    p0[r] = (sel && kk <= qq) ? fmaf(slope2, (float)crow(r, 0), p0[r]) : NEG; p1[r] = (sel && kk + 32 <= qq) ? fmaf(slope2, (float)crow(r, 0), p1[r]) : NEG; }
            } else {
#pragma unroll
                for (int r = 0; r < 16; ++r) { p0[r] = sel ? fmaf(slope2, (float)crow(r, 0), p0[r]) : NEG; p1[r] = sel ? fmaf(slope2, (float)crow(r, 0), p1[r]) : NEG; }
            }
            softmax_step(p0, p1, m, l, o);
            pv_tile<2>(o, lds + L_V + buf * VT_BYTES, VS, p0, p1, lane);
            if (has_next) store_tile(lds, buf ^ 1, tr, tid);
            __syncthreads();
            if (!has_next) break;
            buf ^= 1; j = jn;
        }
        const float sc = g1 / l;
#pragma unroll
        for (int r = 0; r < 16; ++r) { y[0][r] += o[0][r] * sc; y[1][r] += o[1][r] * sc; }
    }
    {
        float m = NEG, l = 0.f; f32x16 o[2];
#pragma unroll
        for (int r = 0; r < 16; ++r) { o[0][r] = 0.f; o[1][r] = 0.f; }
        const bf16* Kb = KV + (size_t)b * T * 1536 + 1024 + g * 64; const bf16* Vb = KV + (size_t)b * T * 1536 + 1280 + g * 64;
        const int jlast = (qb >= 8) ? qb - 8 : 0;
        int j = qb, buf = 0;
        { const TileRegs tr = load_tile(Kb + (size_t)(64 * j) * 1536, Vb + (size_t)(64 * j) * 1536, 1536, tid); store_tile(lds, 0, tr, tid); }
        __syncthreads();
        for (;;) {
            const bool has_next = j > jlast; TileRegs tr;
            if (has_next) tr = load_tile(Kb + (size_t)(64 * (j - 1)) * 1536, Vb + (size_t)(64 * (j - 1)) * 1536, 1536, tid);
            const float b0 = sl4h - slope2 * (float)(t - 64 * j);
            f32x16 p0, p1; qk_tile(p0, p1, lds + L_K + buf * KT_BYTES, qf, r32, hi, b0, b0 + 32.0f * slope2);
            if (j == qb) {
#pragma unroll
                for (int r = 0; r < 16; ++r) { const int kk = crow(r, hi);
                    p0[r] = (kk <= qq) ? fmaf(slope2, (float)crow(r, 0), p0[r]) : NEG; p1[r] = (kk + 32 <= qq) ? fmaf(slope2, (float)crow(r, 0), p1[r]) : NEG; }
            } else if (j == qb - 8) {
#pragma unroll
                for (int r = 0; r < 16; ++r) { const int kk = crow(r, hi);
                    p0[r] = (kk > qq) ? fmaf(slope2, (float)crow(r, 0), p0[r]) : NEG; p1[r] = (kk + 32 > qq) ? fmaf(slope2, (float)crow(r, 0), p1[r]) : NEG; }
            } else {
#pragma unroll
                for (int r = 0; r < 16; ++r) { p0[r] = fmaf(slope2, (float)crow(r, 0), p0[r]); p1[r] = fmaf(slope2, (float)crow(r, 0), p1[r]); }
            }
            softmax_step(p0, p1, m, l, o);
            pv_tile<2>(o, lds + L_V + buf * VT_BYTES, VS, p0, p1, lane);
            if (has_next) store_tile(lds, buf ^ 1, tr, tid);
            __syncthreads();
            if (!has_next) break;
            buf ^= 1; --j;
        }
        const float sc = g2 / l;
#pragma unroll
        for (int r = 0; r < 16; ++r) { y[0][r] += o[0][r] * sc; y[1][r] += o[1][r] * sc; }
    }
#pragma unroll
    for (int db = 0; db < 2; ++db)
#pragma unroll
        for (int i = 0; i < 4; ++i) { v2u wv; wv.x = pk2(y[db][4 * i], y[db][4 * i + 1]); wv.y = pk2(y[db][4 * i + 2], y[db][4 * i + 3]);
            *(v2u*)(QATT + row * 1024 + h * 64 + 32 * db + 8 * i + 4 * hi) = wv; }
}

__device__ __forceinline__ void phase(Frame& F) {
    for (int u = F.vcu; u < 1024; u += F.G) {
        const int slot = u >> 8, c = u & 255, bg = c >> 3, j = c & 7;
        const int qb = (slot == 0) ? 31 - j : (slot == 1) ? 16 + j : (slot == 2) ? 15 - j : j;
        unit(F, bg >> 2, bg & 3, qb);
        __syncthreads();
    }
}
}

namespace xat {
constexpr int KS = 136, VS = 160;
constexpr int KT_BYTES = 64 * KS * 2, VT_BYTES = 64 * VS * 2;
constexpr int L_K = 0, L_V = 2 * KT_BYTES;
struct TileRegs { v4u k[2], v[2]; };
__device__ __forceinline__ TileRegs load_tile(const bf16* Kg, const bf16* Vg, int tid) {
    const int row = tid >> 3, ch = tid & 7; TileRegs r;
    r.k[0] = *(const v4u*)(Kg + (size_t)row * 1024 + ch * 8); r.k[1] = *(const v4u*)(Kg + (size_t)row * 1024 + 64 + ch * 8);
    r.v[0] = *(const v4u*)(Vg + (size_t)row * 1024 + ch * 8); r.v[1] = *(const v4u*)(Vg + (size_t)row * 1024 + 64 + ch * 8); return r;
}
__device__ __forceinline__ void store_tile(LAS unsigned char* lds, int buf, const TileRegs& r, int tid) {
    const int row = tid >> 3, ch = tid & 7;
    *(LAS v4u*)(lds + L_K + buf * KT_BYTES + (row * KS + ch * 8) * 2) = r.k[0]; *(LAS v4u*)(lds + L_K + buf * KT_BYTES + (row * KS + 64 + ch * 8) * 2) = r.k[1];
    *(LAS v4u*)(lds + L_V + buf * VT_BYTES + (row * VS + ch * 8) * 2) = r.v[0]; *(LAS v4u*)(lds + L_V + buf * VT_BYTES + (row * VS + 64 + ch * 8) * 2) = r.v[1];
}
__device__ __forceinline__ void unit(Frame& F, int b, int hx, int qblk) {
    LAS unsigned char* lds = F.lds;
    const int tid = F.tid, lane = F.lane, w = F.wave, r32 = lane & 31, hi = lane >> 5;
    const size_t row = (size_t)b * T + qblk * 256 + w * 32 + r32;
    const bf16* QX = (const bf16*)(F.ws + WS_QX); const bf16* KVM = (const bf16*)(F.ws + WS_KVM) + (size_t)b * NMEM * 1024 + hx * 128; bf16* OX = (bf16*)(F.ws + WS_OX);
    bf16x8 qf[8];
#pragma unroll
    for (int ks = 0; ks < 8; ++ks) qf[ks] = *(const bf16x8*)(QX + row * 512 + hx * 128 + 16 * ks + 8 * hi);
    float m = nsa::NEG, l = 0.f; f32x16 o[4];
#pragma unroll
    for (int db = 0; db < 4; ++db)
#pragma unroll
        for (int r = 0; r < 16; ++r) o[db][r] = 0.f;
    { const TileRegs tr = load_tile(KVM, KVM + 512, tid); store_tile(lds, 0, tr, tid); }
    __syncthreads();
    int buf = 0;
#pragma unroll 1
    for (int j = 0; j < 4; ++j) {
        const bool has_next = j < 3; TileRegs tr;
        if (has_next) tr = load_tile(KVM + (size_t)(64 * (j + 1)) * 1024, KVM + (size_t)(64 * (j + 1)) * 1024 + 512, tid);
        f32x16 p0, p1;
#pragma unroll
        for (int r = 0; r < 16; ++r) { p0[r] = 0.f; p1[r] = 0.f; }
        const LAS unsigned char* Kt = lds + L_K + buf * KT_BYTES;
#pragma unroll
        for (int ks = 0; ks < 8; ++ks) {
            const bf16x8 a0 = *(const LAS bf16x8*)(Kt + (r32 * KS + 16 * ks + 8 * hi) * 2);
            const bf16x8 a1 = *(const LAS bf16x8*)(Kt + ((32 + r32) * KS + 16 * ks + 8 * hi) * 2);
            p0 = __builtin_amdgcn_mfma_f32_32x32x16_bf16(a0, qf[ks], p0, 0, 0, 0);
            p1 = __builtin_amdgcn_mfma_f32_32x32x16_bf16(a1, qf[ks], p1, 0, 0, 0);
        }
        float a = fmaxf(p0[0], p1[0]);
#pragma unroll
        for (int r = 1; r < 16; ++r) a = fmaxf(a, fmaxf(p0[r], p1[r]));
        a = nsa::xhalf_max(a);
        const float mn = fmaxf(m, a), alpha = __builtin_amdgcn_exp2f(m - mn);
        float s = 0.f;
#pragma unroll
        for (int r = 0; r < 16; ++r) { p0[r] = __builtin_amdgcn_exp2f(p0[r] - mn); p1[r] = __builtin_amdgcn_exp2f(p1[r] - mn); s += p0[r] + p1[r]; }
        s = nsa::xhalf_sum(s);
        l = l * alpha + s; m = mn;
#pragma unroll
        for (int db = 0; db < 4; ++db)
#pragma unroll
            for (int r = 0; r < 16; ++r) o[db][r] *= alpha;
        nsa::pv_tile<4>(o, lds + L_V + buf * VT_BYTES, VS, p0, p1, lane);
        if (has_next) store_tile(lds, buf ^ 1, tr, tid);
        __syncthreads();
        buf ^= 1;
    }
    const float inv = 1.0f / l;
#pragma unroll
    for (int db = 0; db < 4; ++db)
#pragma unroll
        for (int i = 0; i < 4; ++i) { v2u wv; wv.x = pk2(o[db][4 * i] * inv, o[db][4 * i + 1] * inv); wv.y = pk2(o[db][4 * i + 2] * inv, o[db][4 * i + 3] * inv);
            *(v2u*)(OX + row * 512 + hx * 128 + 32 * db + 8 * i + 4 * hi) = wv; }
}
__device__ __forceinline__ void phase(Frame& F) {
    for (int u = F.vcu; u < NB * 4 * 8; u += F.G) { unit(F, u >> 5, (u >> 3) & 3, u & 7); __syncthreads(); }
}
}

namespace hg {
constexpr int QS = 136, TS = 160;
constexpr int L_QD = 0, L_KD = L_QD + 64 * QS * 2, L_KE = L_KD + 64 * QS * 2, L_V = L_KE + 64 * TS * 2, L_S = L_V + 64 * TS * 2, L_TOT = L_S + 128 * TS * 2,
              L_BLAST = L_TOT + 8 * 128 * 4, L_SSQ = L_BLAST + 128 * 4, L_GN = L_SSQ + 4 * 64 * 4, L_END = L_GN + 128 * 4;
static_assert(L_END <= RING_BYTES, "hgrn LDS");
struct Raw { unsigned q[8], f[8], v[8]; };
__device__ __forceinline__ Raw load_raw(const bf16* QA, const half_t* LOGF, const bf16* IB, size_t base, int n, int w, int lane) {
    Raw r;
#pragma unroll
    for (int i = 0; i < 8; ++i) { const size_t o = base + (size_t)(n * 64 + 8 * w + i) * 1024 + 2 * lane;
        r.q[i] = *(const unsigned*)(QA + o); r.f[i] = *(const unsigned*)(LOGF + o); r.v[i] = *(const unsigned*)(IB + o); }
    return r;
}
__device__ __forceinline__ bf16x8 tr_frag(const LAS unsigned char* tile, int stride, int R0, int C0, int rstep, int lane) {
    const int i16 = lane & 15, g1 = (lane >> 4) & 1;
    const LAS unsigned char* a = tile + ((R0 + (i16 >> 2)) * stride + C0 + 16 * g1 + 4 * (i16 & 3)) * 2;
    const s16x4 lo = nsa::tr_read(a), hi4 = nsa::tr_read(a + rstep * stride * 2);
    return (bf16x8){lo[0], lo[1], lo[2], lo[3], hi4[0], hi4[1], hi4[2], hi4[3]};
}
__device__ __forceinline__ void unit(Frame& F, int b, int h, const float* g_norm) {
    LAS unsigned char* lds = F.lds;
    const int tid = F.tid, lane = F.lane, w = F.wave, r32 = lane & 31, hi = lane >> 5, cb = w & 1, vb = w >> 1;
    bf16* QA = (bf16*)(F.ws + WS_QA); const half_t* LOGF = (const half_t*)(F.ws + WS_LOGF); const bf16* IB = (const bf16*)(F.ws + WS_I);
    LAS float* totL = (LAS float*)(lds + L_TOT); LAS float* blastL = (LAS float*)(lds + L_BLAST); LAS float* ssqL = (LAS float*)(lds + L_SSQ); LAS float* gnL = (LAS float*)(lds + L_GN);
    for (int i = tid; i < 128 * TS * 2 / 4; i += NTHREADS) ((LAS unsigned*)(lds + L_S))[i] = 0u;
    if (tid < 128) gnL[tid] = g_norm[tid];
    f32x16 S0, S1;
#pragma unroll
    for (int r = 0; r < 16; ++r) { S0[r] = 0.f; S1[r] = 0.f; }
    const size_t base = (size_t)b * T * 1024 + h * 128;
    Raw nxt = load_raw(QA, LOGF, IB, base, 0, w, lane);
#pragma unroll 1
    for (int n = 0; n < 32; ++n) {
        const Raw cur = nxt;
        typedef _Float16 h2 __attribute__((ext_vector_type(2)));
        typedef float f2 __attribute__((ext_vector_type(2)));
        float bl0[8], bl1[8]; float s0 = 0.f, s1 = 0.f;
#pragma unroll
        for (int i = 0; i < 8; ++i) { const h2 lh = __builtin_bit_cast(h2, cur.f[i]); s0 += (float)lh[0]; s1 += (float)lh[1]; bl0[i] = s0; bl1[i] = s1; }
        *(LAS f2*)(totL + w * 128 + 2 * lane) = (f2){s0, s1};
        __syncthreads();
        if (n + 1 < 32) nxt = load_raw(QA, LOGF, IB, base, n + 1, w, lane);
        float off0 = 0.f, off1 = 0.f, all0 = 0.f, all1 = 0.f;
#pragma unroll
        for (int ww = 0; ww < 8; ++ww) { const f2 tt = *(const LAS f2*)(totL + ww * 128 + 2 * lane); all0 += tt[0]; all1 += tt[1]; if (ww < w) { off0 += tt[0]; off1 += tt[1]; } }
        if (w == 0) *(LAS f2*)(blastL + 2 * lane) = (f2){all0, all1};
#pragma unroll
        for (int i = 0; i < 8; ++i) {
            const int rowl = 8 * w + i;
            const h2 lh = __builtin_bit_cast(h2, cur.f[i]);
            const float l0 = (float)lh[0], l1 = (float)lh[1];
            const float k0 = 1.0f - __builtin_amdgcn_exp2f(l0), k1 = 1.0f - __builtin_amdgcn_exp2f(l1);
            const float b0 = off0 + bl0[i], b1 = off1 + bl1[i];
            const float q0 = bflo(cur.q[i]), q1 = bfhi(cur.q[i]);
            *(LAS unsigned*)(lds + L_QD + (rowl * QS + 2 * lane) * 2) = pk2(q0 * __builtin_amdgcn_exp2f(b0), q1 * __builtin_amdgcn_exp2f(b1));
            *(LAS unsigned*)(lds + L_KD + (rowl * QS + 2 * lane) * 2) = pk2(k0 * __builtin_amdgcn_exp2f(-b0), k1 * __builtin_amdgcn_exp2f(-b1));
            *(LAS unsigned*)(lds + L_KE + (rowl * TS + 2 * lane) * 2) = pk2(k0 * __builtin_amdgcn_exp2f(all0 - b0), k1 * __builtin_amdgcn_exp2f(all1 - b1));
            *(LAS unsigned*)(lds + L_V + (rowl * TS + 2 * lane) * 2) = cur.v[i];
        }
        __syncthreads();
        bf16x8 bq[8];
#pragma unroll
        for (int ks = 0; ks < 8; ++ks) bq[ks] = *(const LAS bf16x8*)(lds + L_QD + ((32 * cb + r32) * QS + 16 * ks + 8 * hi) * 2);
        f32x16 O;
#pragma unroll
        for (int r = 0; r < 16; ++r) O[r] = 0.f;
#pragma unroll
        for (int sb = 0; sb < 2; ++sb) {
            if (sb <= cb) {
                f32x16 P;
#pragma unroll
                for (int r = 0; r < 16; ++r) P[r] = 0.f;
#pragma unroll
                for (int ks = 0; ks < 8; ++ks) { const bf16x8 a = *(const LAS bf16x8*)(lds + L_KD + ((32 * sb + r32) * QS + 16 * ks + 8 * hi) * 2);
                    P = __builtin_amdgcn_mfma_f32_32x32x16_bf16(a, bq[ks], P, 0, 0, 0); }
                if (sb == cb) {
#pragma unroll
                    for (int r = 0; r < 16; ++r) if (nsa::crow(r, hi) > r32) P[r] = 0.f;
                }
#pragma unroll
                for (int s = 0; s < 2; ++s) {
                    const bf16x8 pf = nsa::pack_p(P, s);
                    const bf16x8 vf = tr_frag(lds + L_V, TS, 32 * sb + 16 * s + 4 * hi, 32 * vb, 8, lane);
                    O = __builtin_amdgcn_mfma_f32_32x32x16_bf16(vf, pf, O, 0, 0, 0);
                }
            }
        }
#pragma unroll
        for (int ks = 0; ks < 8; ++ks) { const bf16x8 sf = tr_frag(lds + L_S, TS, 16 * ks + 8 * hi, 32 * vb, 4, lane);
            O = __builtin_amdgcn_mfma_f32_32x32x16_bf16(sf, bq[ks], O, 0, 0, 0); }
        { float q = 0.f;
#pragma unroll
          for (int r = 0; r < 16; ++r) q += O[r] * O[r];
          q = nsa::xhalf_sum(q);
          if (hi == 0) ssqL[vb * 64 + 32 * cb + r32] = q; }
        { const float d0 = __builtin_amdgcn_exp2f(blastL[64 * cb + r32]), d1 = __builtin_amdgcn_exp2f(blastL[64 * cb + 32 + r32]);
#pragma unroll
          for (int r = 0; r < 16; ++r) { S0[r] *= d0; S1[r] *= d1; }
#pragma unroll
          for (int ss = 0; ss < 4; ++ss) {
              const bf16x8 vf = tr_frag(lds + L_V, TS, 16 * ss + 8 * hi, 32 * vb, 4, lane);
              const bf16x8 k0f = tr_frag(lds + L_KE, TS, 16 * ss + 8 * hi, 64 * cb, 4, lane);
              const bf16x8 k1f = tr_frag(lds + L_KE, TS, 16 * ss + 8 * hi, 64 * cb + 32, 4, lane);
              S0 = __builtin_amdgcn_mfma_f32_32x32x16_bf16(vf, k0f, S0, 0, 0, 0);
              S1 = __builtin_amdgcn_mfma_f32_32x32x16_bf16(vf, k1f, S1, 0, 0, 0);
          } }
        __syncthreads();
#pragma unroll
        for (int i = 0; i < 4; ++i) {
            v2u a; a.x = pk2(S0[4 * i], S0[4 * i + 1]); a.y = pk2(S0[4 * i + 2], S0[4 * i + 3]);
            v2u c; c.x = pk2(S1[4 * i], S1[4 * i + 1]); c.y = pk2(S1[4 * i + 2], S1[4 * i + 3]);
            *(LAS v2u*)(lds + L_S + ((64 * cb + r32) * TS + 32 * vb + 8 * i + 4 * hi) * 2) = a;
            *(LAS v2u*)(lds + L_S + ((64 * cb + 32 + r32) * TS + 32 * vb + 8 * i + 4 * hi) * 2) = c;
        }
        { const int c = 32 * cb + r32;
          const float tot = (ssqL[c] + ssqL[64 + c]) + (ssqL[128 + c] + ssqL[192 + c]);
          const float rs = __builtin_amdgcn_rsqf(tot * (1.0f / 128.0f) + EPS);
          bf16* orow = QA + base + (size_t)(n * 64 + c) * 1024 + 32 * vb + 4 * hi;
#pragma unroll
          for (int i = 0; i < 4; ++i) { const f32x4 g4 = *(const LAS f32x4*)(gnL + 32 * vb + 8 * i + 4 * hi);
              v2u wv; wv.x = pk2(O[4 * i] * rs * g4[0], O[4 * i + 1] * rs * g4[1]); wv.y = pk2(O[4 * i + 2] * rs * g4[2], O[4 * i + 3] * rs * g4[3]);
              *(v2u*)(orow + 8 * i) = wv; } }
    }
    __syncthreads();
}
__device__ __forceinline__ void phase(Frame& F, const float* g_norm) {
    for (int u = F.vcu; u < 64; u += F.G) unit(F, u >> 3, u & 7, g_norm);
}
}

namespace cmpr {
constexpr int XS = 72;
constexpr int L_X = 0, L_PART = 16 * 34 * XS * 2, L_HID = L_PART + 2 * 128 * 32 * 4, L_END = L_HID + 32 * 129 * 4;
static_assert(L_END <= RING_BYTES, "compress LDS");
__device__ __forceinline__ void unit(Frame& F, int b, int g, int which, int nq, const float* w2, const float* c1) {
    LAS unsigned char* lds = F.lds;
    const int tid = F.tid, lane = F.lane, w = F.wave, r32 = lane & 31, hi = lane >> 5, jb = w & 3, kh = w >> 2;
    const bf16* KV = (const bf16*)(F.ws + WS_KV) + (size_t)b * T * 1536 + which * 256 + g * 64;
    const bf16* W1T = (const bf16*)(F.ws + (which ? WS_WC1V : WS_WC1K));
    for (int c = tid; c < 528 * 8; c += NTHREADS) {
        const int tl = c >> 3, ch = c & 7; int tg = 512 * nq + tl; tg = tg > T - 1 ? T - 1 : tg;
        const v4u v = *(const v4u*)(KV + (size_t)tg * 1536 + ch * 8);
        *(LAS v4u*)(lds + L_X + (((tl & 15) * 34 + (tl >> 4)) * XS + ch * 8) * 2) = v;
    }
    __syncthreads();
    f32x16 acc;
#pragma unroll
    for (int r = 0; r < 16; ++r) acc[r] = 0.f;
    const bf16* wrow = W1T + (size_t)(32 * jb + r32) * 2048 + 8 * hi;
#pragma unroll 2
    for (int li = 0; li < 16; ++li) {
        const int l = 16 * kh + li;
        const int slot = (l & 15) * 34 + r32 + (l >> 4);
#pragma unroll
        for (int ks = 0; ks < 4; ++ks) {
            const bf16x8 a = *(const bf16x8*)(wrow + 64 * l + 16 * ks);
            const bf16x8 x = *(const LAS bf16x8*)(lds + L_X + (slot * XS + 16 * ks + 8 * hi) * 2);
            acc = __builtin_amdgcn_mfma_f32_32x32x16_bf16(a, x, acc, 0, 0, 0);
        }
    }
    LAS float* part = (LAS float*)(lds + L_PART);
#pragma unroll
    for (int r = 0; r < 16; ++r) part[(kh * 128 + 32 * jb + nsa::crow(r, hi)) * 32 + r32] = acc[r];
    __syncthreads();
    LAS float* hid = (LAS float*)(lds + L_HID);
    { const int n = tid & 31, j0 = (tid >> 5) * 8;
#pragma unroll
      for (int e = 0; e < 8; ++e) { const int j = j0 + e; hid[n * 129 + j] = silu(part[j * 32 + n] + part[(128 + j) * 32 + n] + c1[j]); } }
    __syncthreads();
    { const int n = tid >> 4, d4 = (tid & 15) * 4; f32x4 o = (f32x4){0.f, 0.f, 0.f, 0.f};
      for (int j = 0; j < 128; ++j) { const float hv = hid[n * 129 + j]; const f32x4 wv = *(const f32x4*)(w2 + j * 64 + d4); o += hv * wv; }
      const int ng = 32 * nq + n;
      if (ng < 127) { bf16* dst = (bf16*)(F.ws + (which ? WS_VC : WS_KC)) + ((size_t)(b * 4 + g) * 128 + ng) * 64 + d4;
          v2u wv; wv.x = pk2(o[0], o[1]); wv.y = pk2(o[2], o[3]); *(v2u*)dst = wv; } }
    __syncthreads();
}
__device__ __forceinline__ void phase(Frame& F, const float* w2k, const float* w2v) {
    const float* c1 = (const float*)(F.ws + WS_LB + 4096);
    for (int u = F.vcu; u < 256; u += F.G) { const int nq = u & 3, which = (u >> 2) & 1, g = (u >> 3) & 3, b = u >> 5;
        unit(F, b, g, which, nq, which ? w2v : w2k, c1 + which * 128); }
}
__device__ __forceinline__ void c1_prologue(Frame& F, int which, const float* pe, const float* w1) {
    LAS float* red = (LAS float*)F.lds;
    const int j = F.tid & 127, part = F.tid >> 7; float a = 0.f;
    for (int i = part * 512; i < part * 512 + 512; ++i) a += pe[i] * w1[(size_t)i * 128 + j];
    red[part * 128 + j] = a;
    __syncthreads();
    if (F.tid < 128) ((float*)(F.ws + WS_LB + 4096))[which * 128 + F.tid] = (red[F.tid] + red[128 + F.tid]) + (red[256 + F.tid] + red[384 + F.tid]);
    __syncthreads();
}
}

#ifndef MK_PER_PHASE_LAUNCH
#define MK_PER_PHASE_LAUNCH 0
#endif
constexpr int N_PHASES = 13;
struct Args { const float* in[24]; float* out; unsigned char* ws; int ph_lo, ph_hi; };

__global__ void __launch_bounds__(NTHREADS, 2) mk_fwd(Args args) {
    extern __shared__ __attribute__((aligned(16))) unsigned char lds_raw[];
    Frame F;
    F.lds = (LAS unsigned char*)lds_raw;
    F.tid = threadIdx.x; F.lane = F.tid & 63; F.wave = __builtin_amdgcn_readfirstlane(F.tid >> 6);
    F.G = gridDim.x; { const int bx = blockIdx.x; F.vcu = (F.G % 8 == 0) ? (bx % 8) * (F.G / 8) + bx / 8 : bx; }
    F.ws = args.ws; F.dout = (unsigned char*)args.out;
    volatile LAS unsigned* MISC = (volatile LAS unsigned*)(F.lds + MISC_OFF);
    for (int u = F.tid; u < (LDS_BYTES - RING_BYTES) / 4; u += NTHREADS) ((LAS unsigned*)(F.lds + RING_BYTES))[u] = 0u;
    __syncthreads();
    unsigned* ctl = (unsigned*)(F.ws + WS_CTL);
    XcdBarrier bar; bar.bar = ctl + CW_BAR; bar.x = 0; bar.st = nullptr;
    if (!MK_PER_PHASE_LAUNCH) bar = xcd_barrier_post(ctl + CW_BAR, MISC + 8);
    const int lo = args.ph_lo, hi = args.ph_hi;
#define IN(k) (lo <= (k) && (k) < hi)
#define SEAM(k) do { if (IN(k) && IN((k) + 1)) xcd_barrier(bar); } while (0)
    unsigned char* ws = F.ws;
    const float* x = args.in[0];
    float* hbuf = args.out;
    float* ss1 = (float*)(ws + CTL_SS1); float* ss2 = (float*)(ws + CTL_SS2); float* ss3 = (float*)(ws + CTL_SS3);
    const int gw = F.vcu * NWAVES + F.wave, NGW = F.G * NWAVES;

    if (IN(0)) {
        int cur = 0;
        const float* w_in = args.in[3];
        bf16* WIN = (bf16*)(ws + WS_WIN);
        transpose_job(F, w_in, INW, 1024, 0, 3072, WIN, 0, 0, cur);
        transpose_job(F, w_in, INW, 1024, 3072, 1024, WIN, 7936, 0, cur);
        transpose_job(F, w_in, INW, 1024, 4096, 2560, WIN, 3072, 0, cur);
        transpose_job(F, w_in, INW, 1024, 6656, 48, WIN, 7680, 0, cur);
        transpose_job(F, w_in, INW, 1024, 6704, 2048, WIN, 5632, 0, cur);
        transpose_job(F, args.in[12], 1024, 1024, 0, 1024, (bf16*)(ws + WS_WPR), 0, 0, cur);
        transpose_job(F, args.in[13], 1024, 1024, 0, 1024, (bf16*)(ws + WS_WPA), 0, 0, cur);
        transpose_job(F, args.in[14], 1024, 1024, 0, 1024, (bf16*)(ws + WS_WOUT), 0, 0, cur);
        transpose_job(F, args.in[17], 512, 1024, 0, 512, (bf16*)(ws + WS_WXQ), 0, 0, cur);
        transpose_job(F, args.in[18], 1024, 1024, 0, 1024, (bf16*)(ws + WS_WXKV), 0, 0, cur);
        transpose_job(F, args.in[19], 1024, 512, 0, 1024, (bf16*)(ws + WS_WXO), 0, 0, cur);
        transpose_job(F, args.in[7], 128, 2048, 0, 128, (bf16*)(ws + WS_WC1K), 0, 0, cur);
        transpose_job(F, args.in[10], 128, 2048, 0, 128, (bf16*)(ws + WS_WC1V), 0, 0, cur);
        __syncthreads();
        for (int m = gw; m < M; m += NGW) rms_row_to_bf16(x + (size_t)m * 1024, args.in[2], (bf16*)(ws + WS_A) + (size_t)m * 1024, F.lane);
        for (int m = gw; m < NB * NMEM; m += NGW) rms_row_to_bf16(args.in[1] + (size_t)m * 1024, args.in[16], (bf16*)(ws + WS_MEMN) + (size_t)m * 1024, F.lane);
        if (blockIdx.x == 1) cmpr::c1_prologue(F, 0, args.in[6], args.in[7]);
        if (blockIdx.x == 2) cmpr::c1_prologue(F, 1, args.in[9], args.in[10]);
        if (blockIdx.x == 0) { const float* lbr = args.in[4]; float* lb = (float*)(ws + WS_LB);
            for (int c = F.tid; c < 1024; c += NTHREADS) lb[c] = 1.0f / (1.0f + __expf(lbr[1024 + c] - lbr[c])); }
    }
    SEAM(0);
    if (IN(1)) {
        { pg8::Gemm g{(const pg8::bf16_t*)(ws + WS_A), (const pg8::bf16_t*)(ws + WS_WIN), M, 31 * 256, 1024}; pg8::StaticOrder S; S.init(M, 31 * 256, F.G, (int)blockIdx.x);
          epi::EpiInProj E{ws, F.dout, 0};
          pg8::gemm_phase<epi::EpiInProj, pg8::StaticOrder, true, true>(F.lds, g, S, E); }
        { pg8::Gemm g{(const pg8::bf16_t*)(ws + WS_MEMN), (const pg8::bf16_t*)(ws + WS_WXKV), NB * NMEM, 1024, 1024}; pg8::StaticOrder S; S.init(NB * NMEM, 1024, F.G, (int)blockIdx.x);
          epi::EpiStore E{(unsigned short*)(ws + WS_KVM), 1024};
          pg8::gemm_phase<epi::EpiStore, pg8::StaticOrder, true, true>(F.lds, g, S, E); }
    }
    SEAM(1);
    if (IN(2)) {
        if (F.vcu < 64) hg::phase(F, args.in[5]);
        else { Frame F2 = F; F2.vcu = F.vcu - 64; F2.G = F.G - 64; cmpr::phase(F2, args.in[8], args.in[11]); }
    }
    SEAM(2);
    if (IN(3)) {
        nsa::phase(F);
        { pg8::Gemm g{(const pg8::bf16_t*)(ws + WS_A), (const pg8::bf16_t*)(ws + WS_WIN) + (size_t)31 * 256 * 1024, M, 1024, 1024}; pg8::StaticOrder S; S.init(M, 1024, F.G, (int)blockIdx.x);
          epi::EpiInProj E{ws, F.dout, 31};
          pg8::gemm_phase<epi::EpiInProj, pg8::StaticOrder, true, true>(F.lds, g, S, E); }
    }
    SEAM(3);
    if (IN(4)) {
        { pg8::Gemm g{(const pg8::bf16_t*)(ws + WS_QATT), (const pg8::bf16_t*)(ws + WS_WPA), M, 1024, 1024}; pg8::StaticOrder S; S.init(M, 1024, F.G, (int)blockIdx.x);
          epi::EpiGateMul E{(const unsigned short*)(F.dout + 32 * MiB), (unsigned short*)(ws + WS_MERGED), 0};
          pg8::gemm_phase<epi::EpiGateMul, pg8::StaticOrder, true, true>(F.lds, g, S, E); }
        { pg8::Gemm g{(const pg8::bf16_t*)(ws + WS_QA), (const pg8::bf16_t*)(ws + WS_WPR), M, 1024, 1024}; pg8::StaticOrder S; S.init(M, 1024, F.G, (int)blockIdx.x);
          epi::EpiGateMul E{(const unsigned short*)(F.dout), (unsigned short*)(ws + WS_MERGED), 1};
          pg8::gemm_phase<epi::EpiGateMul, pg8::StaticOrder, true, true>(F.lds, g, S, E); }
    }
    SEAM(4);
    if (IN(5)) {
        { pg8::Gemm g{(const pg8::bf16_t*)(ws + WS_MERGED), (const pg8::bf16_t*)(ws + WS_WOUT), M, 1024, 1024}; pg8::StaticOrder S; S.init(M, 1024, F.G, (int)blockIdx.x);
          epi::EpiResid E{x, hbuf, args.in[15], (unsigned short*)(ws + WS_A), ss1};
          pg8::gemm_phase<epi::EpiResid, pg8::StaticOrder, true, true>(F.lds, g, S, E); }
        int cur = 0;
        transpose_job(F, args.in[21], 2 * DFF, 1024, 0, DFF, (bf16*)(ws + WS_WGU), 0, 1, cur);
        transpose_job(F, args.in[21], 2 * DFF, 1024, DFF, DFF, (bf16*)(ws + WS_WGU), 128, 1, cur);
        transpose_job(F, args.in[22], 1024, DFF, 0, 1024, (bf16*)(ws + WS_WDN), 0, 0, cur);
    }
    SEAM(5);
    if (IN(6)) {
        pg8::Gemm g{(const pg8::bf16_t*)(ws + WS_A), (const pg8::bf16_t*)(ws + WS_WXQ), M, 512, 1024}; pg8::StaticOrder S; S.init(M, 512, F.G, (int)blockIdx.x);
        epi::EpiRowScale E{ss1, (unsigned short*)(ws + WS_QX), 512, XSCALE};
        pg8::gemm_phase<epi::EpiRowScale, pg8::StaticOrder, true, true>(F.lds, g, S, E);
    }
    SEAM(6);
    if (IN(7)) xat::phase(F);
    SEAM(7);
    if (IN(8)) {
        pg8::Gemm g{(const pg8::bf16_t*)(ws + WS_OX), (const pg8::bf16_t*)(ws + WS_WXO), M, 1024, 512}; pg8::StaticOrder S; S.init(M, 1024, F.G, (int)blockIdx.x);
        epi::EpiResid E{hbuf, hbuf, args.in[20], (unsigned short*)(ws + WS_QA), ss2};
        pg8::gemm_phase<epi::EpiResid, pg8::StaticOrder, true, true>(F.lds, g, S, E);
    }
    SEAM(8);
    if (IN(9)) {
        pg8::Gemm g{(const pg8::bf16_t*)(ws + WS_QA), (const pg8::bf16_t*)(ws + WS_WGU), M, 2 * DFF, 1024}; pg8::StaticOrder S; S.init(M, 2 * DFF, F.G, (int)blockIdx.x);
        epi::EpiSwiglu E{ss2, (unsigned short*)(ws + WS_ACT)};
        pg8::gemm_phase<epi::EpiSwiglu, pg8::StaticOrder, true, true>(F.lds, g, S, E);
    }
    SEAM(9);
    if (IN(10)) {
        pg8::Gemm g{(const pg8::bf16_t*)(ws + WS_ACT), (const pg8::bf16_t*)(ws + WS_WDN), M, 1024, DFF}; pg8::StaticOrder S; S.init(M, 1024, F.G, (int)blockIdx.x);
        epi::EpiResid E{hbuf, hbuf, nullptr, nullptr, ss3};
        pg8::gemm_phase<epi::EpiResid, pg8::StaticOrder, true, true>(F.lds, g, S, E);
    }
    SEAM(10);
    if (IN(11)) {
        const float* gf = args.in[23];
        for (int m = gw; m < M; m += NGW) {
            const float r = __builtin_amdgcn_rsqf(ss3[m] * (1.0f / 1024.0f) + EPS);
            GAS f32x4* hr = (GAS f32x4*)(hbuf + (size_t)m * 1024) + F.lane; const GAS f32x4* gr = (const GAS f32x4*)gf + F.lane;
#pragma unroll
            for (int j = 0; j < 4; ++j) { const f32x4 v = hr[64 * j], gg = gr[64 * j]; hr[64 * j] = v * r * gg; }
        }
    }
#undef IN
#undef SEAM
}

extern "C" void kernel_launch(void* const* d_in, const int* in_sizes, int n_in, void* d_out, int out_size, void* d_ws, size_t ws_size, hipStream_t stream) {
    static int grid = 0;
    if (grid == 0) {
        if (n_in != 24 || out_size != M * D || ws_size < WS_END) { fprintf(stderr, "kernel_launch: unexpected shapes (n_in %d out %d ws %zu)\n", n_in, out_size, ws_size); grid = -1; return; }
        int dev = 0, cus = 0, per_cu = 0;
        if (hipGetDevice(&dev) != hipSuccess || hipDeviceGetAttribute(&cus, hipDeviceAttributeMultiprocessorCount, dev) != hipSuccess) { grid = -1; return; }
        if (hipFuncSetAttribute((const void*)mk_fwd, hipFuncAttributeMaxDynamicSharedMemorySize, LDS_BYTES) != hipSuccess) { fprintf(stderr, "kernel_launch: hipFuncSetAttribute failed\n"); grid = -1; return; }
        if (hipOccupancyMaxActiveBlocksPerMultiprocessor(&per_cu, (const void*)mk_fwd, NTHREADS, LDS_BYTES) != hipSuccess || per_cu < 1) { fprintf(stderr, "kernel_launch: occupancy query says %d blocks per CU\n", per_cu); grid = -1; (void)hipGetLastError(); return; }
        (void)hipGetLastError();
        grid = cus;
    }
    if (grid < 0) return;
    if (hipMemsetAsync((char*)d_ws + WS_CTL, 0, CTL_ZERO_BYTES, stream) != hipSuccess) return;
    Args a{};
    for (int i = 0; i < 24; ++i) a.in[i] = (const float*)d_in[i];
    a.out = (float*)d_out; a.ws = (unsigned char*)d_ws;
#if MK_PER_PHASE_LAUNCH
    for (int p = 0; p < N_PHASES; ++p) { a.ph_lo = p; a.ph_hi = p + 1; hipLaunchKernelGGL(mk_fwd, dim3(grid), dim3(NTHREADS), LDS_BYTES, stream, a); }
#else
    a.ph_lo = 0; a.ph_hi = N_PHASES;
    hipLaunchKernelGGL(mk_fwd, dim3(grid), dim3(NTHREADS), LDS_BYTES, stream, a);
#endif
}
```

Measured before the change: 1.522 ms.

## Rebalance persistent-kernel phases and restructure NSA selection and tile loading

Splits the input projection GEMM into pieces that run alongside the HGRN2 recurrence and compression phases. Moves the memory KV projection to run concurrently with the cross-attention Q projection. Rewrites the NSA unit to load paired 64-row blocks, replace the iterative top-k pick with a streaming insertion sort, and stage outputs through LDS into a separate buffer. It also changes the bf16 packing to a native convert and recomputes lane ids with inline asm to lower register pressure. Together these aim to cut idle CUs at phase seams and reduce ALU work, at the cost of an extra phase boundary and more complex scheduling.

```diff
diff --git a/kernel.hip b/kernel.hip
--- a/kernel.hip
+++ b/kernel.hip
@@ -66,8 +66,9 @@
     }
 };
 template <class Epi, class Sched, bool ALIGN_EPI = false, bool SP2 = false>
-__device__ __forceinline__ void gemm_phase(PG8_LAS unsigned char* lds, const Gemm g, const Sched& S, const Epi& E) {
-    const int tid = threadIdx.x, wid = __builtin_amdgcn_readfirstlane(tid >> 6), lane = tid & 63, wr = wid >> 2, wc = wid & 3, fr = lane & 15, fq = lane >> 4;
+__device__ __forceinline__ void gemm_phase(PG8_LAS unsigned char* lds, const Gemm g, const Sched& S, const Epi& E, const int wave_in) {
+    int lane_; asm volatile("v_mbcnt_lo_u32_b32 %0, -1, 0\n\tv_mbcnt_hi_u32_b32 %0, -1, %0" : "=v"(lane_));
+    const int wid = wave_in, lane = lane_, tid = wid * 64 + lane, wr = wid >> 2, wc = wid & 3, fr = lane & 15, fq = lane >> 4;
     const int K = g.K, nt = K / BK;
     unsigned voffA[2], voffB[2];
 #pragma unroll
@@ -219,6 +220,7 @@
 constexpr size_t WS_QA = 74 * MiB;
 constexpr size_t WS_LOGF = 106 * MiB;
 constexpr size_t WS_WGU = 106 * MiB, WS_WDN = 117 * MiB;
+constexpr size_t WS_YA = 106 * MiB;
 constexpr size_t WS_I = 138 * MiB;
 constexpr size_t WS_MERGED = 138 * MiB, WS_QX = 138 * MiB, WS_OX = 154 * MiB;
 constexpr size_t WS_QATT = 170 * MiB;
@@ -233,7 +235,8 @@
 
 #define RLX_AGENT __ATOMIC_RELAXED, __HIP_MEMORY_SCOPE_AGENT
 __device__ __forceinline__ unsigned f2bf(float f) { unsigned u = __builtin_bit_cast(unsigned, f); return (u + 0x7fffu + ((u >> 16) & 1u)) >> 16; }
-__device__ __forceinline__ unsigned pk2(float lo, float hi) { return f2bf(lo) | (f2bf(hi) << 16); }
+typedef float f32x2_t __attribute__((ext_vector_type(2))); typedef __bf16 bf16x2_t __attribute__((ext_vector_type(2)));
+__device__ __forceinline__ unsigned pk2(float lo, float hi) { f32x2_t v = {lo, hi}; bf16x2_t b = __builtin_convertvector(v, bf16x2_t); return __builtin_bit_cast(unsigned, b); }
 __device__ __forceinline__ float bf2f(unsigned short b) { return __builtin_bit_cast(float, (unsigned)b << 16); }
 __device__ __forceinline__ float bflo(unsigned w) { return __builtin_bit_cast(float, w << 16); }
 __device__ __forceinline__ float bfhi(unsigned w) { return __builtin_bit_cast(float, w & 0xffff0000u); }
@@ -251,6 +254,8 @@
     for (int o = 1; o < 64; o <<= 1) v = fmaxf(v, __shfl_xor(v, o));
     return v;
 }
+
+__device__ __forceinline__ int lane_id_volatile() { int l; asm volatile("v_mbcnt_lo_u32_b32 %0, -1, 0\n\tv_mbcnt_hi_u32_b32 %0, -1, %0" : "=v"(l)); return l; }
 #define XB_TMO      128
 #define XB_XCNT(j)  (256  + 64 * (j))
 #define XB_XSUB(j)  (1280 + 64 * (j))
@@ -782,12 +787,55 @@
     for (int r = 0; r < 16; ++r) { o[0][r] *= alpha; o[1][r] *= alpha; }
 }
 
+
+constexpr int K2_BYTES = 128 * KS * 2, V2_BYTES = 128 * VS * 2;
+constexpr int YROW = 136;
+constexpr int M_K = 0, M_V = 2 * K2_BYTES, M_IMP = M_V + 2 * V2_BYTES, M_SEL = M_IMP + 64 * 33 * 4, M_UNI = M_SEL + 256, M_Y = M_UNI + 16, M_END = M_Y + 8 * 32 * YROW;
+static_assert(M_END <= RING_BYTES, "nsa LDS");
+__device__ __forceinline__ TileRegs load1(const bf16* Kg, const bf16* Vg, int ld, int r0, int tid) {
+    const int row = tid >> 3, ch = tid & 7; TileRegs r;
+    if (r0 >= 0) { r.k = *(const v4u*)(Kg + (size_t)(r0 + row) * ld + ch * 8); r.v = *(const v4u*)(Vg + (size_t)(r0 + row) * ld + ch * 8); }
+    else { r.k = (v4u){0u, 0u, 0u, 0u}; r.v = (v4u){0u, 0u, 0u, 0u}; }
+    return r;
+}
+__device__ __forceinline__ void store1(LAS unsigned char* lds, int buf, int half, const TileRegs& r, int tid) {
+    const int row = 64 * half + (tid >> 3), ch = tid & 7;
+    *(LAS v4u*)(lds + M_K + buf * K2_BYTES + (row * KS + ch * 8) * 2) = r.k;
+    *(LAS v4u*)(lds + M_V + buf * V2_BYTES + (row * VS + ch * 8) * 2) = r.v;
+}
+__device__ __forceinline__ void bias_mask(f32x16& p0, f32x16& p1, int mode, int qq, int hi, float slope2) {
+    if (mode == 0) {
+#pragma unroll
+        for (int r = 0; r < 16; ++r) { p0[r] = fmaf(slope2, (float)crow(r, 0), p0[r]); p1[r] = fmaf(slope2, (float)crow(r, 0), p1[r]); }
+    } else {
+        int thr = qq - 4 * hi; asm volatile("" : "+v"(thr));
+        if (mode == 1) {
+#pragma unroll
+            for (int r = 0; r < 16; ++r) { p0[r] = (crow(r, 0) <= thr) ? fmaf(slope2, (float)crow(r, 0), p0[r]) : NEG; p1[r] = (crow(r, 0) + 32 <= thr) ? fmaf(slope2, (float)crow(r, 0), p1[r]) : NEG; }
+        } else {
+#pragma unroll
+            for (int r = 0; r < 16; ++r) { p0[r] = (crow(r, 0) > thr) ? fmaf(slope2, (float)crow(r, 0), p0[r]) : NEG; p1[r] = (crow(r, 0) + 32 > thr) ? fmaf(slope2, (float)crow(r, 0), p1[r]) : NEG; }
+        }
+    }
+}
+__device__ __forceinline__ void block_step(LAS unsigned char* lds, int buf, int half, const bf16x8 (&qf)[4], int j, int mode, bool sel,
+                                           int t, int qq, int r32, int hi, int lane, float slope2, float sl4h, float& m, float& l, f32x16 (&o)[2]) {
+    if (mode == 3) return;
+    if (__builtin_amdgcn_ballot_w64(sel) == 0ull) return;
+    const float bj = sl4h - slope2 * (float)(t - 64 * j) + (sel ? 0.f : NEG);
+    f32x16 p0, p1;
+    qk_tile(p0, p1, lds + M_K + buf * K2_BYTES + half * 64 * KS * 2, qf, r32, hi, bj, bj + 32.0f * slope2);
+    bias_mask(p0, p1, mode, qq, hi, slope2);
+    softmax_step(p0, p1, m, l, o);
+    pv_tile<2>(o, lds + M_V + buf * V2_BYTES + half * 64 * VS * 2, VS, p0, p1, lane);
+}
+
 __device__ __forceinline__ void unit(Frame& F, int b, int g, int qb) {
     LAS unsigned char* lds = F.lds;
     const int tid = F.tid, lane = F.lane, w = F.wave, hg = w >> 1, qh = w & 1, r32 = lane & 31, hi = lane >> 5;
     const int h = g * 4 + hg, qq = qh * 32 + r32, t = 64 * qb + qq;
     const size_t row = (size_t)b * T + t;
-    bf16* QATT = (bf16*)(F.ws + WS_QATT); const bf16* KV = (const bf16*)(F.ws + WS_KV);
+    const bf16* QATT = (const bf16*)(F.ws + WS_QATT); bf16* YA = (bf16*)(F.ws + WS_YA); const bf16* KV = (const bf16*)(F.ws + WS_KV);
     const float slope2 = __builtin_amdgcn_exp2f(-0.5f * (float)(h + 1)) * LOG2E;
     bf16x8 qf[4];
 #pragma unroll
@@ -795,113 +843,124 @@
     const float sl4h = slope2 * (float)(4 * hi);
     const bf16* GATES = (const bf16*)(F.ws + WS_GATES);
     const float g0 = bf2f(GATES[row * 64 + h * 3 + 0]), g1 = bf2f(GATES[row * 64 + h * 3 + 1]), g2 = bf2f(GATES[row * 64 + h * 3 + 2]);
-    LAS float* impL = (LAS float*)(lds + L_IMP);
+    LAS float* impL = (LAS float*)(lds + M_IMP);
     for (int i = tid; i < 64 * 33; i += NTHREADS) impL[i] = 0.f;
-    f32x16 y[2];
+    LAS unsigned char* yl = lds + M_Y + (w * 32 + r32) * YROW + 8 * hi;
     {
-        const int ntile = (qb >= 16) ? 2 : 1;
         const bf16* KC = (const bf16*)(F.ws + WS_KC) + (size_t)(b * 4 + g) * 128 * 64; const bf16* VC = (const bf16*)(F.ws + WS_VC) + (size_t)(b * 4 + g) * 128 * 64;
-        for (int tau = 0; tau < ntile; ++tau) { const TileRegs tr = load_tile(KC + tau * 64 * 64, VC + tau * 64 * 64, 64, tid); store_tile(lds, tau, tr, tid); }
-        __syncthreads();
-        const float cj = slope2 * ((float)t - 15.5f);
-        const float sl16 = 16.0f * slope2;
+        { const TileRegs ta = load1(KC, VC, 64, 0, tid), tb = load1(KC, VC, 64, 64, tid); store1(lds, 0, 0, ta, tid); store1(lds, 0, 1, tb, tid); }
+        __syncthreads();
+        const float cj = slope2 * ((float)t - 15.5f), sl16 = 16.0f * slope2;
+        const float b0 = 16.0f * sl4h - cj;
+        int nthr = ((t - 31) >> 4) - 4 * hi; asm volatile("" : "+v"(nthr));
         float m = NEG, l = 0.f;
-        for (int tau = 0; tau < ntile; ++tau) {
-            f32x16 p0, p1; const float b0 = 16.0f * sl4h + (float)(1024 * tau) * slope2 - cj;
-            qk_tile(p0, p1, lds + L_K + tau * KT_BYTES, qf, r32, hi, b0, b0 + 512.0f * slope2);
+#pragma unroll 1
+        for (int blk = 0; blk < 2; ++blk) {
+            f32x16 p0, p1; const float bi = b0 + (float)(1024 * blk) * slope2;
+            qk_tile(p0, p1, lds + M_K + blk * 64 * KS * 2, qf, r32, hi, bi, bi + 512.0f * slope2);
             float a = NEG;
 #pragma unroll
-            for (int r = 0; r < 16; ++r) { const int n0 = 64 * tau + crow(r, hi), n1 = n0 + 32;
-                p0[r] = (16 * n0 + 31 <= t) ? fmaf(sl16, (float)crow(r, 0), p0[r]) : NEG;
-                p1[r] = (16 * n1 + 31 <= t) ? fmaf(sl16, (float)crow(r, 0), p1[r]) : NEG;
+            for (int r = 0; r < 16; ++r) { const int c0 = 64 * blk + crow(r, 0), c1 = c0 + 32;
+                p0[r] = (c0 <= nthr) ? fmaf(sl16, (float)crow(r, 0), p0[r]) : NEG;
+                p1[r] = (c1 <= nthr) ? fmaf(sl16, (float)crow(r, 0), p1[r]) : NEG;
                 a = fmaxf(a, fmaxf(p0[r], p1[r])); }
             a = xhalf_max(a);
             const float mn = fmaxf(m, a); float sacc = 0.f;
 #pragma unroll
-            for (int r = 0; r < 16; ++r) { const int n0 = 64 * tau + crow(r, hi), n1 = n0 + 32;
-                sacc += ((16 * n0 + 31 <= t) ? __builtin_amdgcn_exp2f(p0[r] - mn) : 0.f) + ((16 * n1 + 31 <= t) ? __builtin_amdgcn_exp2f(p1[r] - mn) : 0.f); }
+            for (int r = 0; r < 16; ++r) { const int c0 = 64 * blk + crow(r, 0), c1 = c0 + 32;
+                sacc += ((c0 <= nthr) ? __builtin_amdgcn_exp2f(p0[r] - mn) : 0.f) + ((c1 <= nthr) ? __builtin_amdgcn_exp2f(p1[r] - mn) : 0.f); }
             l = l * __builtin_amdgcn_exp2f(m - mn) + xhalf_sum(sacc); m = mn;
         }
         const float inv = (l > 0.f) ? 1.0f / l : 0.f;
         f32x16 o[2];
 #pragma unroll
         for (int r = 0; r < 16; ++r) { o[0][r] = 0.f; o[1][r] = 0.f; }
-        for (int tau = 0; tau < ntile; ++tau) {
-            f32x16 p0, p1; const float b0 = 16.0f * sl4h + (float)(1024 * tau) * slope2 - cj;
-            qk_tile(p0, p1, lds + L_K + tau * KT_BYTES, qf, r32, hi, b0, b0 + 512.0f * slope2);
-#pragma unroll
-            for (int r = 0; r < 16; ++r) { const int n0 = 64 * tau + crow(r, hi), n1 = n0 + 32;
-                p0[r] = (16 * n0 + 31 <= t) ? __builtin_amdgcn_exp2f(fmaf(sl16, (float)crow(r, 0), p0[r]) - m) * inv : 0.f;
-                p1[r] = (16 * n1 + 31 <= t) ? __builtin_amdgcn_exp2f(fmaf(sl16, (float)crow(r, 0), p1[r]) - m) * inv : 0.f; }
+#pragma unroll 1
+        for (int blk = 0; blk < 2; ++blk) {
+            f32x16 p0, p1; const float bi = b0 + (float)(1024 * blk) * slope2;
+            qk_tile(p0, p1, lds + M_K + blk * 64 * KS * 2, qf, r32, hi, bi, bi + 512.0f * slope2);
+#pragma unroll
+            for (int r = 0; r < 16; ++r) { const int c0 = 64 * blk + crow(r, 0), c1 = c0 + 32;
+                p0[r] = (c0 <= nthr) ? __builtin_amdgcn_exp2f(fmaf(sl16, (float)crow(r, 0), p0[r]) - m) * inv : 0.f;
+                p1[r] = (c1 <= nthr) ? __builtin_amdgcn_exp2f(fmaf(sl16, (float)crow(r, 0), p1[r]) - m) * inv : 0.f; }
 #pragma unroll
             for (int i = 0; i < 4; ++i) {
-                const int s0 = 16 * tau + 2 * i + hi, s1 = s0 + 8;
+                const int s0 = 16 * blk + 2 * i + hi, s1 = s0 + 8;
                 __hip_atomic_fetch_add(&impL[qq * 33 + s0], (p0[4 * i] + p0[4 * i + 1]) + (p0[4 * i + 2] + p0[4 * i + 3]), __ATOMIC_RELAXED, __HIP_MEMORY_SCOPE_WORKGROUP);
                 __hip_atomic_fetch_add(&impL[qq * 33 + s0 + 1], p0[4 * i + 3], __ATOMIC_RELAXED, __HIP_MEMORY_SCOPE_WORKGROUP);
                 __hip_atomic_fetch_add(&impL[qq * 33 + s1], (p1[4 * i] + p1[4 * i + 1]) + (p1[4 * i + 2] + p1[4 * i + 3]), __ATOMIC_RELAXED, __HIP_MEMORY_SCOPE_WORKGROUP);
                 if (s1 + 1 < 32) __hip_atomic_fetch_add(&impL[qq * 33 + s1 + 1], p1[4 * i + 3], __ATOMIC_RELAXED, __HIP_MEMORY_SCOPE_WORKGROUP);
             }
-            pv_tile<2>(o, lds + L_V + tau * VT_BYTES, VS, p0, p1, lane);
-        }
-#pragma unroll
-        for (int r = 0; r < 16; ++r) { y[0][r] = o[0][r] * g0; y[1][r] = o[1][r] * g0; }
+            pv_tile<2>(o, lds + M_V + blk * 64 * VS * 2, VS, p0, p1, lane);
+        }
+#pragma unroll
+        for (int db = 0; db < 2; ++db)
+#pragma unroll
+            for (int i = 0; i < 4; ++i) { v2u wv; wv.x = pk2(o[db][4 * i] * g0, o[db][4 * i + 1] * g0); wv.y = pk2(o[db][4 * i + 2] * g0, o[db][4 * i + 3] * g0); *(LAS v2u*)(yl + 64 * db + 16 * i) = wv; }
     }
     __syncthreads();
     if (w == 0) {
         unsigned mask;
         if (qb <= 7) mask = (2u << qb) - 1u;
         else {
-            float iv[32];
-#pragma unroll
-            for (int s = 0; s < 32; ++s) iv[s] = impL[lane * 33 + s];
-            mask = 1u | (1u << qb) | (1u << (qb - 1));
-#pragma unroll 1
-            for (int pick = 0; pick < 5; ++pick) { float best = -1.0f; int bi = 1;
-#pragma unroll
-                for (int s = 1; s < 31; ++s) { const bool ok = (s <= qb - 2) && !((mask >> s) & 1u) && (iv[s] > best); best = ok ? iv[s] : best; bi = ok ? s : bi; }
-                mask |= 1u << bi; }
-        }
-        ((LAS unsigned*)(lds + L_SEL))[lane] = mask;
+            float v0 = -1.f, v1 = -1.f, v2 = -1.f, v3 = -1.f, v4 = -1.f; int i0 = 0, i1 = 0, i2 = 0, i3 = 0, i4 = 0;
+#pragma unroll
+            for (int c0 = 1; c0 < 31; c0 += 6) {
+                float xv[6];
+#pragma unroll
+                for (int e = 0; e < 6; ++e) { const int sx = c0 + e; xv[e] = (sx < 31) ? impL[lane * 33 + sx] : -1.f; }
+#pragma unroll
+                for (int e = 0; e < 6; ++e) { const int sx = c0 + e; if (sx < 31) {
+                    const float x = (sx <= qb - 2) ? xv[e] : -1.f;
+                    bool c = x > v4; v4 = c ? x : v4; i4 = c ? sx : i4;
+                    c = v4 > v3; { const float tv = c ? v4 : v3; v4 = c ? v3 : v4; v3 = tv; const int ti = c ? i4 : i3; i4 = c ? i3 : i4; i3 = ti; }
+                    c = v3 > v2; { const float tv = c ? v3 : v2; v3 = c ? v2 : v3; v2 = tv; const int ti = c ? i3 : i2; i3 = c ? i2 : i3; i2 = ti; }
+                    c = v2 > v1; { const float tv = c ? v2 : v1; v2 = c ? v1 : v2; v1 = tv; const int ti = c ? i2 : i1; i2 = c ? i1 : i2; i1 = ti; }
+                    c = v1 > v0; { const float tv = c ? v1 : v0; v1 = c ? v0 : v1; v0 = tv; const int ti = c ? i1 : i0; i1 = c ? i0 : i1; i0 = ti; } } }
+                asm volatile("" ::: "memory");
+            }
+            mask = 1u | (1u << qb) | (1u << (qb - 1)) | (1u << i0) | (1u << i1) | (1u << i2) | (1u << i3) | (1u << i4);
+        }
+        ((LAS unsigned*)(lds + M_SEL))[lane] = mask;
         unsigned un = mask;
 #pragma unroll
         for (int o = 1; o < 64; o <<= 1) un |= (unsigned)__shfl_xor((int)un, o);
-        if (lane == 0) *(LAS unsigned*)(lds + L_UNI) = un;
+        if (lane == 0) *(LAS unsigned*)(lds + M_UNI) = un;
     }
     __syncthreads();
-    const unsigned selm = ((const LAS unsigned*)(lds + L_SEL))[qq];
-    const unsigned uni = *(const LAS unsigned*)(lds + L_UNI);
+    const unsigned selm = ((const LAS unsigned*)(lds + M_SEL))[qq];
+    const unsigned uni = *(const LAS unsigned*)(lds + M_UNI);
+    { const bf16* qp = QATT + row * 1024 + h * 64 + 8 * hi; asm volatile("" : "+v"(qp));
+#pragma unroll
+      for (int ks = 0; ks < 4; ++ks) qf[ks] = *(const bf16x8*)(qp + 16 * ks); }
     {
         float m = NEG, l = 0.f; f32x16 o[2];
 #pragma unroll
         for (int r = 0; r < 16; ++r) { o[0][r] = 0.f; o[1][r] = 0.f; }
         const bf16* Kb = KV + (size_t)b * T * 1536 + 512 + g * 64; const bf16* Vb = KV + (size_t)b * T * 1536 + 768 + g * 64;
-        unsigned rem = uni; int j = __builtin_ctz(rem); rem &= rem - 1u; int buf = 0;
-        { const TileRegs tr = load_tile(Kb + (size_t)(64 * j) * 1536, Vb + (size_t)(64 * j) * 1536, 1536, tid); store_tile(lds, 0, tr, tid); }
+        unsigned rem = uni;
+        int ja = __builtin_ctz(rem); rem &= rem - 1u; int jb = rem ? __builtin_ctz(rem) : -1; if (rem) rem &= rem - 1u;
+        int buf = 0;
+        { const TileRegs ta = load1(Kb, Vb, 1536, 64 * ja, tid), tb = load1(Kb, Vb, 1536, jb < 0 ? -1 : 64 * jb, tid); store1(lds, 0, 0, ta, tid); store1(lds, 0, 1, tb, tid); }
         __syncthreads();
         for (;;) {
-            const bool has_next = rem != 0u; int jn = 0; TileRegs tr;
-            if (has_next) { jn = __builtin_ctz(rem); rem &= rem - 1u; tr = load_tile(Kb + (size_t)(64 * jn) * 1536, Vb + (size_t)(64 * jn) * 1536, 1536, tid); }
-            const float b0 = sl4h - slope2 * (float)(t - 64 * j);
-            f32x16 p0, p1; qk_tile(p0, p1, lds + L_K + buf * KT_BYTES, qf, r32, hi, b0, b0 + 32.0f * slope2);
-            const bool sel = (selm >> j) & 1u;
-            if (j == qb) {
-#pragma unroll
-                for (int r = 0; r < 16; ++r) { const int kk = crow(r, hi);
-                    p0[r] = (sel && kk <= qq) ? fmaf(slope2, (float)crow(r, 0), p0[r]) : NEG; p1[r] = (sel && kk + 32 <= qq) ? fmaf(slope2, (float)crow(r, 0), p1[r]) : NEG; }
-            } else {
-#pragma unroll
-                for (int r = 0; r < 16; ++r) { p0[r] = sel ? fmaf(slope2, (float)crow(r, 0), p0[r]) : NEG; p1[r] = sel ? fmaf(slope2, (float)crow(r, 0), p1[r]) : NEG; }
-            }
-            softmax_step(p0, p1, m, l, o);
-            pv_tile<2>(o, lds + L_V + buf * VT_BYTES, VS, p0, p1, lane);
-            if (has_next) store_tile(lds, buf ^ 1, tr, tid);
+            const bool has_next = rem != 0u; int na = 0, nb = -1; TileRegs tr;
+            if (has_next) { na = __builtin_ctz(rem); rem &= rem - 1u; nb = rem ? __builtin_ctz(rem) : -1; if (rem) rem &= rem - 1u;
+                tr = load1(Kb, Vb, 1536, 64 * na, tid); }
+            block_step(lds, buf, 0, qf, ja, (ja == qb) ? 1 : 0, (selm >> ja) & 1u, t, qq, r32, hi, lane, slope2, sl4h, m, l, o);
+            if (has_next) { store1(lds, buf ^ 1, 0, tr, tid); tr = load1(Kb, Vb, 1536, nb < 0 ? -1 : 64 * nb, tid); }
+            block_step(lds, buf, 1, qf, jb, (jb < 0) ? 3 : ((jb == qb) ? 1 : 0), (jb >= 0) && ((selm >> jb) & 1u), t, qq, r32, hi, lane, slope2, sl4h, m, l, o);
+            if (has_next) store1(lds, buf ^ 1, 1, tr, tid);
             __syncthreads();
             if (!has_next) break;
-            buf ^= 1; j = jn;
+            buf ^= 1; ja = na; jb = nb;
         }
         const float sc = g1 / l;
 #pragma unroll
-        for (int r = 0; r < 16; ++r) { y[0][r] += o[0][r] * sc; y[1][r] += o[1][r] * sc; }
+        for (int db = 0; db < 2; ++db)
+#pragma unroll
+            for (int i = 0; i < 4; ++i) { const v2u pv = *(const LAS v2u*)(yl + 64 * db + 16 * i); v2u wv;
+                wv.x = pk2(bflo(pv.x) + o[db][4 * i] * sc, bfhi(pv.x) + o[db][4 * i + 1] * sc); wv.y = pk2(bflo(pv.y) + o[db][4 * i + 2] * sc, bfhi(pv.y) + o[db][4 * i + 3] * sc); *(LAS v2u*)(yl + 64 * db + 16 * i) = wv; }
     }
     {
         float m = NEG, l = 0.f; f32x16 o[2];
@@ -909,42 +968,28 @@
         for (int r = 0; r < 16; ++r) { o[0][r] = 0.f; o[1][r] = 0.f; }
         const bf16* Kb = KV + (size_t)b * T * 1536 + 1024 + g * 64; const bf16* Vb = KV + (size_t)b * T * 1536 + 1280 + g * 64;
         const int jlast = (qb >= 8) ? qb - 8 : 0;
-        int j = qb, buf = 0;
-        { const TileRegs tr = load_tile(Kb + (size_t)(64 * j) * 1536, Vb + (size_t)(64 * j) * 1536, 1536, tid); store_tile(lds, 0, tr, tid); }
+        int ja = qb, jb = (qb - 1 >= jlast) ? qb - 1 : -1, buf = 0;
+        { const TileRegs ta = load1(Kb, Vb, 1536, 64 * ja, tid), tb = load1(Kb, Vb, 1536, jb < 0 ? -1 : 64 * jb, tid); store1(lds, 0, 0, ta, tid); store1(lds, 0, 1, tb, tid); }
         __syncthreads();
         for (;;) {
-            const bool has_next = j > jlast; TileRegs tr;
-            if (has_next) tr = load_tile(Kb + (size_t)(64 * (j - 1)) * 1536, Vb + (size_t)(64 * (j - 1)) * 1536, 1536, tid);
-            const float b0 = sl4h - slope2 * (float)(t - 64 * j);
-            f32x16 p0, p1; qk_tile(p0, p1, lds + L_K + buf * KT_BYTES, qf, r32, hi, b0, b0 + 32.0f * slope2);
-            if (j == qb) {
-#pragma unroll
-                for (int r = 0; r < 16; ++r) { const int kk = crow(r, hi);
-                    p0[r] = (kk <= qq) ? fmaf(slope2, (float)crow(r, 0), p0[r]) : NEG; p1[r] = (kk + 32 <= qq) ? fmaf(slope2, (float)crow(r, 0), p1[r]) : NEG; }
-            } else if (j == qb - 8) {
-#pragma unroll
-                for (int r = 0; r < 16; ++r) { const int kk = crow(r, hi);
-                    p0[r] = (kk > qq) ? fmaf(slope2, (float)crow(r, 0), p0[r]) : NEG; p1[r] = (kk + 32 > qq) ? fmaf(slope2, (float)crow(r, 0), p1[r]) : NEG; }
-            } else {
-#pragma unroll
-                for (int r = 0; r < 16; ++r) { p0[r] = fmaf(slope2, (float)crow(r, 0), p0[r]); p1[r] = fmaf(slope2, (float)crow(r, 0), p1[r]); }
-            }
-            softmax_step(p0, p1, m, l, o);
-            pv_tile<2>(o, lds + L_V + buf * VT_BYTES, VS, p0, p1, lane);
-            if (has_next) store_tile(lds, buf ^ 1, tr, tid);
+            const int na = ja - 2; const bool has_next = (jb >= 0) && (na >= jlast); const int nb = (na - 1 >= jlast) ? na - 1 : -1; TileRegs tr;
+            if (has_next) tr = load1(Kb, Vb, 1536, 64 * na, tid);
+            block_step(lds, buf, 0, qf, ja, (ja == qb) ? 1 : ((ja == qb - 8) ? 2 : 0), true, t, qq, r32, hi, lane, slope2, sl4h, m, l, o);
+            if (has_next) { store1(lds, buf ^ 1, 0, tr, tid); tr = load1(Kb, Vb, 1536, nb < 0 ? -1 : 64 * nb, tid); }
+            block_step(lds, buf, 1, qf, jb, (jb < 0) ? 3 : ((jb == qb - 8) ? 2 : 0), jb >= 0, t, qq, r32, hi, lane, slope2, sl4h, m, l, o);
+            if (has_next) store1(lds, buf ^ 1, 1, tr, tid);
             __syncthreads();
             if (!has_next) break;
-            buf ^= 1; --j;
+            buf ^= 1; ja = na; jb = nb;
         }
         const float sc = g2 / l;
 #pragma unroll
-        for (int r = 0; r < 16; ++r) { y[0][r] += o[0][r] * sc; y[1][r] += o[1][r] * sc; }
-    }
-#pragma unroll
-    for (int db = 0; db < 2; ++db)
-#pragma unroll
-        for (int i = 0; i < 4; ++i) { v2u wv; wv.x = pk2(y[db][4 * i], y[db][4 * i + 1]); wv.y = pk2(y[db][4 * i + 2], y[db][4 * i + 3]);
-            *(v2u*)(QATT + row * 1024 + h * 64 + 32 * db + 8 * i + 4 * hi) = wv; }
+        for (int db = 0; db < 2; ++db)
+#pragma unroll
+            for (int i = 0; i < 4; ++i) { const v2u pv = *(const LAS v2u*)(yl + 64 * db + 16 * i); v2u wv;
+                wv.x = pk2(bflo(pv.x) + o[db][4 * i] * sc, bfhi(pv.x) + o[db][4 * i + 1] * sc); wv.y = pk2(bflo(pv.y) + o[db][4 * i + 2] * sc, bfhi(pv.y) + o[db][4 * i + 3] * sc);
+                *(v2u*)(YA + row * 1024 + h * 64 + 32 * db + 8 * i + 4 * hi) = wv; }
+    }
 }
 
 __device__ __forceinline__ void phase(Frame& F) {
@@ -1053,6 +1098,7 @@
     const s16x4 lo = nsa::tr_read(a), hi4 = nsa::tr_read(a + rstep * stride * 2);
     return (bf16x8){lo[0], lo[1], lo[2], lo[3], hi4[0], hi4[1], hi4[2], hi4[3]};
 }
+template <bool STORE>
 __device__ __forceinline__ void unit(Frame& F, int b, int h, const float* g_norm) {
     LAS unsigned char* lds = F.lds;
     const int tid = F.tid, lane = F.lane, w = F.wave, r32 = lane & 31, hi = lane >> 5, cb = w & 1, vb = w >> 1;
@@ -1155,12 +1201,13 @@
 #pragma unroll
           for (int i = 0; i < 4; ++i) { const f32x4 g4 = *(const LAS f32x4*)(gnL + 32 * vb + 8 * i + 4 * hi);
               v2u wv; wv.x = pk2(O[4 * i] * rs * g4[0], O[4 * i + 1] * rs * g4[1]); wv.y = pk2(O[4 * i + 2] * rs * g4[2], O[4 * i + 3] * rs * g4[3]);
-              *(v2u*)(orow + 8 * i) = wv; } }
+              if (STORE) *(v2u*)(orow + 8 * i) = wv; else asm volatile("" :: "v"(wv.x), "v"(wv.y)); } }
     }
     __syncthreads();
 }
+template <bool STORE>
 __device__ __forceinline__ void phase(Frame& F, const float* g_norm) {
-    for (int u = F.vcu; u < 64; u += F.G) unit(F, u >> 3, u & 7, g_norm);
+    for (int u = F.vcu; u < 64; u += F.G) unit<STORE>(F, u >> 3, u & 7, g_norm);
 }
 }
 
@@ -1255,6 +1302,7 @@
     const int gw = F.vcu * NWAVES + F.wave, NGW = F.G * NWAVES;
 
     if (IN(0)) {
+        F.lane = lane_id_volatile(); F.tid = F.wave * 64 + F.lane;
         int cur = 0;
         const float* w_in = args.in[3];
         bf16* WIN = (bf16*)(ws + WS_WIN);
@@ -1281,76 +1329,81 @@
     }
     SEAM(0);
     if (IN(1)) {
-        { pg8::Gemm g{(const pg8::bf16_t*)(ws + WS_A), (const pg8::bf16_t*)(ws + WS_WIN), M, 31 * 256, 1024}; pg8::StaticOrder S; S.init(M, 31 * 256, F.G, (int)blockIdx.x);
-          epi::EpiInProj E{ws, F.dout, 0};
-          pg8::gemm_phase<epi::EpiInProj, pg8::StaticOrder, true, true>(F.lds, g, S, E); }
-        { pg8::Gemm g{(const pg8::bf16_t*)(ws + WS_MEMN), (const pg8::bf16_t*)(ws + WS_WXKV), NB * NMEM, 1024, 1024}; pg8::StaticOrder S; S.init(NB * NMEM, 1024, F.G, (int)blockIdx.x);
-          epi::EpiStore E{(unsigned short*)(ws + WS_KVM), 1024};
-          pg8::gemm_phase<epi::EpiStore, pg8::StaticOrder, true, true>(F.lds, g, S, E); }
+        pg8::Gemm g{(const pg8::bf16_t*)(ws + WS_A), (const pg8::bf16_t*)(ws + WS_WIN), M, 12 * 256, 1024}; pg8::StaticOrder S; S.init(M, 12 * 256, F.G, (int)blockIdx.x);
+        epi::EpiInProj E{ws, F.dout, 0};
+        pg8::gemm_phase<epi::EpiInProj, pg8::StaticOrder, true, true>(F.lds, g, S, E, F.wave);
     }
     SEAM(1);
     if (IN(2)) {
-        if (F.vcu < 64) hg::phase(F, args.in[5]);
-        else { Frame F2 = F; F2.vcu = F.vcu - 64; F2.G = F.G - 64; cmpr::phase(F2, args.in[8], args.in[11]); }
+        if ((int)blockIdx.x < 64) { Frame F2 = F; F2.lane = lane_id_volatile(); F2.tid = F.wave * 64 + F2.lane; F2.vcu = (int)blockIdx.x; F2.G = 64; hg::phase<true>(F2, args.in[5]); }
+        else { pg8::Gemm g{(const pg8::bf16_t*)(ws + WS_A), (const pg8::bf16_t*)(ws + WS_WIN) + (size_t)12 * 256 * 1024, M, 18 * 256, 1024}; pg8::StaticOrder S; S.init(M, 18 * 256, F.G - 64, (int)blockIdx.x - 64);
+          epi::EpiInProj E{ws, F.dout, 12};
+          pg8::gemm_phase<epi::EpiInProj, pg8::StaticOrder, true, true>(F.lds, g, S, E, F.wave); }
     }
     SEAM(2);
     if (IN(3)) {
-        nsa::phase(F);
-        { pg8::Gemm g{(const pg8::bf16_t*)(ws + WS_A), (const pg8::bf16_t*)(ws + WS_WIN) + (size_t)31 * 256 * 1024, M, 1024, 1024}; pg8::StaticOrder S; S.init(M, 1024, F.G, (int)blockIdx.x);
-          epi::EpiInProj E{ws, F.dout, 31};
-          pg8::gemm_phase<epi::EpiInProj, pg8::StaticOrder, true, true>(F.lds, g, S, E); }
+        { pg8::Gemm g{(const pg8::bf16_t*)(ws + WS_A), (const pg8::bf16_t*)(ws + WS_WIN) + (size_t)30 * 256 * 1024, M, 5 * 256, 1024}; pg8::StaticOrder S; S.init(M, 5 * 256, F.G, (int)blockIdx.x);
+          epi::EpiInProj E{ws, F.dout, 30};
+          pg8::gemm_phase<epi::EpiInProj, pg8::StaticOrder, true, true>(F.lds, g, S, E, F.wave); }
+        if ((int)blockIdx.x >= 64) { Frame F2 = F; F2.lane = lane_id_volatile(); F2.tid = F.wave * 64 + F2.lane; F2.vcu = (int)blockIdx.x - 64; F2.G = F.G - 64; cmpr::phase(F2, args.in[8], args.in[11]); }
     }
     SEAM(3);
-    if (IN(4)) {
-        { pg8::Gemm g{(const pg8::bf16_t*)(ws + WS_QATT), (const pg8::bf16_t*)(ws + WS_WPA), M, 1024, 1024}; pg8::StaticOrder S; S.init(M, 1024, F.G, (int)blockIdx.x);
+    if (IN(4)) { Frame Fp = F; Fp.lane = lane_id_volatile(); Fp.tid = F.wave * 64 + Fp.lane; nsa::phase(Fp); }
+    SEAM(4);
+    if (IN(5)) {
+        { pg8::Gemm g{(const pg8::bf16_t*)(ws + WS_YA), (const pg8::bf16_t*)(ws + WS_WPA), M, 1024, 1024}; pg8::StaticOrder S; S.init(M, 1024, F.G, (int)blockIdx.x);
           epi::EpiGateMul E{(const unsigned short*)(F.dout + 32 * MiB), (unsigned short*)(ws + WS_MERGED), 0};
-          pg8::gemm_phase<epi::EpiGateMul, pg8::StaticOrder, true, true>(F.lds, g, S, E); }
+          pg8::gemm_phase<epi::EpiGateMul, pg8::StaticOrder, true, true>(F.lds, g, S, E, F.wave); }
         { pg8::Gemm g{(const pg8::bf16_t*)(ws + WS_QA), (const pg8::bf16_t*)(ws + WS_WPR), M, 1024, 1024}; pg8::StaticOrder S; S.init(M, 1024, F.G, (int)blockIdx.x);
           epi::EpiGateMul E{(const unsigned short*)(F.dout), (unsigned short*)(ws + WS_MERGED), 1};
-          pg8::gemm_phase<epi::EpiGateMul, pg8::StaticOrder, true, true>(F.lds, g, S, E); }
-    }
-    SEAM(4);
-    if (IN(5)) {
+          pg8::gemm_phase<epi::EpiGateMul, pg8::StaticOrder, true, true>(F.lds, g, S, E, F.wave); }
+    }
+    SEAM(5);
+    if (IN(6)) {
         { pg8::Gemm g{(const pg8::bf16_t*)(ws + WS_MERGED), (const pg8::bf16_t*)(ws + WS_WOUT), M, 1024, 1024}; pg8::StaticOrder S; S.init(M, 1024, F.G, (int)blockIdx.x);
           epi::EpiResid E{x, hbuf, args.in[15], (unsigned short*)(ws + WS_A), ss1};
-          pg8::gemm_phase<epi::EpiResid, pg8::StaticOrder, true, true>(F.lds, g, S, E); }
+          pg8::gemm_phase<epi::EpiResid, pg8::StaticOrder, true, true>(F.lds, g, S, E, F.wave); }
+        F.lane = lane_id_volatile(); F.tid = F.wave * 64 + F.lane;
         int cur = 0;
         transpose_job(F, args.in[21], 2 * DFF, 1024, 0, DFF, (bf16*)(ws + WS_WGU), 0, 1, cur);
         transpose_job(F, args.in[21], 2 * DFF, 1024, DFF, DFF, (bf16*)(ws + WS_WGU), 128, 1, cur);
         transpose_job(F, args.in[22], 1024, DFF, 0, 1024, (bf16*)(ws + WS_WDN), 0, 0, cur);
     }
-    SEAM(5);
-    if (IN(6)) {
-        pg8::Gemm g{(const pg8::bf16_t*)(ws + WS_A), (const pg8::bf16_t*)(ws + WS_WXQ), M, 512, 1024}; pg8::StaticOrder S; S.init(M, 512, F.G, (int)blockIdx.x);
-        epi::EpiRowScale E{ss1, (unsigned short*)(ws + WS_QX), 512, XSCALE};
-        pg8::gemm_phase<epi::EpiRowScale, pg8::StaticOrder, true, true>(F.lds, g, S, E);
-    }
     SEAM(6);
-    if (IN(7)) xat::phase(F);
+    if (IN(7)) {
+        if ((int)blockIdx.x < 128) { pg8::Gemm g{(const pg8::bf16_t*)(ws + WS_A), (const pg8::bf16_t*)(ws + WS_WXQ), M, 512, 1024}; pg8::StaticOrder S; S.init(M, 512, 128, (int)blockIdx.x);
+          epi::EpiRowScale E{ss1, (unsigned short*)(ws + WS_QX), 512, XSCALE};
+          pg8::gemm_phase<epi::EpiRowScale, pg8::StaticOrder, true, true>(F.lds, g, S, E, F.wave); }
+        else { pg8::Gemm g{(const pg8::bf16_t*)(ws + WS_MEMN), (const pg8::bf16_t*)(ws + WS_WXKV), NB * NMEM, 1024, 1024}; pg8::StaticOrder S; S.init(NB * NMEM, 1024, 128, (int)blockIdx.x - 128);
+          epi::EpiStore E{(unsigned short*)(ws + WS_KVM), 1024};
+          pg8::gemm_phase<epi::EpiStore, pg8::StaticOrder, true, true>(F.lds, g, S, E, F.wave); }
+    }
     SEAM(7);
-    if (IN(8)) {
+    if (IN(8)) { Frame Fp = F; Fp.lane = lane_id_volatile(); Fp.tid = F.wave * 64 + Fp.lane; xat::phase(Fp); }
+    SEAM(8);
+    if (IN(9)) {
         pg8::Gemm g{(const pg8::bf16_t*)(ws + WS_OX), (const pg8::bf16_t*)(ws + WS_WXO), M, 1024, 512}; pg8::StaticOrder S; S.init(M, 1024, F.G, (int)blockIdx.x);
         epi::EpiResid E{hbuf, hbuf, args.in[20], (unsigned short*)(ws + WS_QA), ss2};
-        pg8::gemm_phase<epi::EpiResid, pg8::StaticOrder, true, true>(F.lds, g, S, E);
-    }
-    SEAM(8);
-    if (IN(9)) {
+        pg8::gemm_phase<epi::EpiResid, pg8::StaticOrder, true, true>(F.lds, g, S, E, F.wave);
+    }
+    SEAM(9);
+    if (IN(10)) {
         pg8::Gemm g{(const pg8::bf16_t*)(ws + WS_QA), (const pg8::bf16_t*)(ws + WS_WGU), M, 2 * DFF, 1024}; pg8::StaticOrder S; S.init(M, 2 * DFF, F.G, (int)blockIdx.x);
         epi::EpiSwiglu E{ss2, (unsigned short*)(ws + WS_ACT)};
-        pg8::gemm_phase<epi::EpiSwiglu, pg8::StaticOrder, true, true>(F.lds, g, S, E);
-    }
-    SEAM(9);
-    if (IN(10)) {
+        pg8::gemm_phase<epi::EpiSwiglu, pg8::StaticOrder, true, true>(F.lds, g, S, E, F.wave);
+    }
+    SEAM(10);
+    if (IN(11)) {
         pg8::Gemm g{(const pg8::bf16_t*)(ws + WS_ACT), (const pg8::bf16_t*)(ws + WS_WDN), M, 1024, DFF}; pg8::StaticOrder S; S.init(M, 1024, F.G, (int)blockIdx.x);
         epi::EpiResid E{hbuf, hbuf, nullptr, nullptr, ss3};
-        pg8::gemm_phase<epi::EpiResid, pg8::StaticOrder, true, true>(F.lds, g, S, E);
-    }
-    SEAM(10);
-    if (IN(11)) {
-        const float* gf = args.in[23];
+        pg8::gemm_phase<epi::EpiResid, pg8::StaticOrder, true, true>(F.lds, g, S, E, F.wave);
+    }
+    SEAM(11);
+    if (IN(12)) {
+        const float* gf = args.in[23]; const int lane_ = lane_id_volatile();
         for (int m = gw; m < M; m += NGW) {
             const float r = __builtin_amdgcn_rsqf(ss3[m] * (1.0f / 1024.0f) + EPS);
-            GAS f32x4* hr = (GAS f32x4*)(hbuf + (size_t)m * 1024) + F.lane; const GAS f32x4* gr = (const GAS f32x4*)gf + F.lane;
+            GAS f32x4* hr = (GAS f32x4*)(hbuf + (size_t)m * 1024) + lane_; const GAS f32x4* gr = (const GAS f32x4*)gf + lane_;
 #pragma unroll
             for (int j = 0; j < 4; ++j) { const f32x4 v = hr[64 * j], gg = gr[64 * j]; hr[64 * j] = v * r * gg; }
         }
```

Result: faster. 1.411 ms (-7.3%).
